# Optimization experiments

Measured on AMD Instinct MI355X. Metric: run time of the kernel, lower is better.

The kernel has to match this reference:

```python
"""Two-layer hybrid flow-matching backbone over latent tokens with an un-noised context prefix.

Inputs: x (BATCH, SEQ, D_MODEL) noisy latent tokens on a grid of width GRID_W;
c (BATCH, D_MODEL) conditioning vector; ctx (BATCH, CTX_LEN, D_MODEL) context tokens;
c_ctx (D_MODEL,) learned context modulation vector; plus per-layer weights.
Output: latent stream (BATCH, SEQ, D_MODEL).
Even layers: bidirectional S5 channel groups || multi-head latent attention heads (one combined
input projection, concatenated outputs, one output projection). Odd layers: windowed GQA with
per-head sink logits in banded blocks. Every layer ends with a SwiGLU FFN; every sub-layer is
pre-RMSNorm + adaLN shift/scale/gate. Context tokens share all weights, are modulated by c_ctx and
read only context; latent tokens read all context plus latent tokens.
"""
import math
import jax, jax.numpy as jnp
from jax import lax

D_MODEL = 1024
BATCH = 2
SEQ = 8192
DEPTH = 2

GRID_W = 64
CTX_LEN = 256
N_EVEN = (DEPTH + 1) // 2
N_ODD = DEPTH // 2
NORM_EPS = 1e-6
ROPE_THETA = 10000.0
Q_BLOCK = 128
N_MOD = 6
S5_WIDTH = D_MODEL // 2
S5_GROUP_DIM = 16
S5_GROUPS = S5_WIDTH // S5_GROUP_DIM
S5_STATE = 64
S5_DT_MIN = 1e-3
S5_DT_MAX = 1e-1
MLA_HEADS = 4
MLA_NOPE = 128
MLA_ROPE = 64
MLA_QK_DIM = MLA_NOPE + MLA_ROPE
MLA_V = 128
MLA_Q_RANK = 384
MLA_KV_RANK = 256
MLA_SCALE = MLA_QK_DIM ** -0.5
A_IN_WIDTH = S5_WIDTH + MLA_Q_RANK + MLA_KV_RANK + MLA_ROPE
A_OUT_WIDTH = S5_WIDTH + MLA_HEADS * MLA_V
WIN_HEADS = 16
WIN_KV_HEADS = 4
WIN_GROUP = WIN_HEADS // WIN_KV_HEADS
WIN_HEAD_DIM = 64
WINDOW = 128
WIN_SCALE = WIN_HEAD_DIM ** -0.5
C_IN_WIDTH = (WIN_HEADS + 2 * WIN_KV_HEADS) * WIN_HEAD_DIM
C_OUT_WIDTH = WIN_HEADS * WIN_HEAD_DIM
FFN_HIDDEN = -(-8 * D_MODEL // (3 * 256)) * 256


def rms_norm(x, gain):
    xf = x.astype(jnp.float32)
    y = xf * lax.rsqrt(jnp.mean(xf * xf, axis=-1, keepdims=True) + NORM_EPS)
    return (y * gain.astype(jnp.float32)).astype(x.dtype)


def ada_modulation(cond, w, b):
    m = (jax.nn.silu(cond) @ w + b)[..., None, :]
    return jnp.split(m, N_MOD, axis=-1)


def modulate(x, gain, shift, scale):
    return rms_norm(x, gain) * (1 + scale) + shift


def grid_rope_tables(rows, rot_dim):
    row = jnp.repeat(jnp.arange(rows, dtype=jnp.int32), GRID_W)
    col = jnp.tile(jnp.arange(GRID_W, dtype=jnp.int32), rows)
    n_freq = rot_dim // 4
    inv_freq = ROPE_THETA ** (-jnp.arange(n_freq, dtype=jnp.float32) / n_freq)
    ang_r = row.astype(jnp.float32)[:, None] * inv_freq
    ang_c = col.astype(jnp.float32)[:, None] * inv_freq
    ang = jnp.concatenate([ang_r, ang_r, ang_c, ang_c], axis=-1)
    return jnp.cos(ang), jnp.sin(ang)


def apply_axial_rope(x, cos, sin):
    x1, x2, x3, x4 = jnp.split(x, 4, axis=-1)
    rot = jnp.concatenate([-x2, x1, -x4, x3], axis=-1)
    return x * cos[:, None, :].astype(x.dtype) + rot * sin[:, None, :].astype(x.dtype)


def swiglu(h, w_gate, w_up, w_down):
    return (jax.nn.silu(h @ w_gate) * (h @ w_up)) @ w_down


def zoh_discretize(lam_re, lam_im, log_step, b_re, b_im):
    lam = lax.complex(lam_re.astype(jnp.float32), lam_im.astype(jnp.float32))
    step = jnp.exp(log_step.astype(jnp.float32))[:, None]
    lam_bar = jnp.exp(lam * step)
    b = lax.complex(b_re.astype(jnp.float32), b_im.astype(jnp.float32))
    b_bar = ((lam_bar - 1.0) / lam)[..., None] * b
    return lam_bar, b_bar


def diag_scan(lam_bar, bu, h0):
    if h0 is not None:
        bu = bu.at[:, 0].add(lam_bar * h0)
    a = jnp.broadcast_to(lam_bar, (1, bu.shape[1]) + lam_bar.shape)

    def combine(left, right):
        a_l, b_l = left
        a_r, b_r = right
        return a_l * a_r, a_r * b_l + b_r

    _, h = lax.associative_scan(combine, (a, bu), axis=1)
    return h


def s5_bidirectional(u_ctx, u_lat, lam_re, lam_im, log_step, b_re, b_im, c_re, c_im,
                     d_skip, w_glu, b_glu, need_ctx):
    def grouped(u):
        return u.reshape(u.shape[0], u.shape[1], S5_GROUPS, S5_GROUP_DIM)

    uc, ul = grouped(u_ctx), grouped(u_lat)
    d = d_skip.reshape(S5_GROUPS, S5_GROUP_DIM).astype(jnp.float32)
    y_lat = ul.astype(jnp.float32) * d
    y_ctx = uc.astype(jnp.float32) * d if need_ctx else None
    for direction in range(2):
        rev = direction == 1
        lam_bar, b_bar = zoh_discretize(lam_re[direction], lam_im[direction], log_step[direction],
                                        b_re[direction], b_im[direction])
        c_mat = lax.complex(c_re[direction].astype(jnp.float32), c_im[direction].astype(jnp.float32))

        def drive(u):
            u = jnp.flip(u, axis=1) if rev else u
            return jnp.einsum('btgs,gps->btgp', u.astype(jnp.complex64), b_bar)

        def readout(h):
            y = jnp.real(jnp.einsum('btgp,gsp->btgs', h, c_mat))
            return jnp.flip(y, axis=1) if rev else y

        h_c = diag_scan(lam_bar, drive(uc), None)
        h_l = diag_scan(lam_bar, drive(ul), h_c[:, -1])
        y_lat = y_lat + readout(h_l)
        if need_ctx:
            y_ctx = y_ctx + readout(h_c)

    def glu(y):
        y = jax.nn.gelu(y.reshape(y.shape[0], y.shape[1], S5_WIDTH))
        return (y * jax.nn.sigmoid(y @ w_glu + b_glu)).astype(u_lat.dtype)

    return (glu(y_ctx) if need_ctx else None), glu(y_lat)


def mla_queries(cq, qa_norm, w_q_b, q_norm, cos, sin):
    b, t, _ = cq.shape
    q = (rms_norm(cq, qa_norm) @ w_q_b).reshape(b, t, MLA_HEADS, MLA_QK_DIM)
    q = rms_norm(q, q_norm)
    if cos is not None:
        q = jnp.concatenate([q[..., :MLA_NOPE], apply_axial_rope(q[..., MLA_NOPE:], cos, sin)], axis=-1)
    return q


def mla_keys_values(ckv, k_rope, kva_norm, w_kv_b, k_norm, cos, sin):
    b, t, _ = ckv.shape
    kv = (rms_norm(ckv, kva_norm) @ w_kv_b).reshape(b, t, MLA_HEADS, MLA_NOPE + MLA_V)
    k_nope, v = kv[..., :MLA_NOPE], kv[..., MLA_NOPE:]
    k_pe = jnp.broadcast_to(k_rope[:, :, None, :], (b, t, MLA_HEADS, MLA_ROPE))
    k = rms_norm(jnp.concatenate([k_nope, k_pe], axis=-1), k_norm)
    if cos is not None:
        k = jnp.concatenate([k[..., :MLA_NOPE], apply_axial_rope(k[..., MLA_NOPE:], cos, sin)], axis=-1)
    return k, v


def full_attention(q, k, v, scale):
    s = jnp.einsum('bqhd,bkhd->bhqk', q, k).astype(jnp.float32) * scale
    p = jax.nn.softmax(s, axis=-1).astype(v.dtype)
    return jnp.einsum('bhqk,bkhd->bqhd', p, v)


def blocked_dense_attention(q, k, v, scale):
    b, n, h, dq = q.shape
    nb = n // Q_BLOCK
    qb = q.reshape(b, nb, Q_BLOCK, h, dq).swapaxes(0, 1)
    out = lax.map(lambda q_blk: full_attention(q_blk, k, v, scale), qb)
    return out.swapaxes(0, 1).reshape(b, n, h * v.shape[-1])


def ssm_mla_mixer(h_ctx, h_lat, w_in, w_out, lam_re, lam_im, log_step, b_re, b_im, c_re, c_im,
                  d_skip, w_glu, b_glu, qa_norm, w_q_b, kva_norm, w_kv_b, q_norm, k_norm,
                  cos, sin, need_ctx):
    cuts = [S5_WIDTH, S5_WIDTH + MLA_Q_RANK, S5_WIDTH + MLA_Q_RANK + MLA_KV_RANK]
    u_c, cq_c, ckv_c, kr_c = jnp.split(h_ctx @ w_in, cuts, axis=-1)
    u_l, cq_l, ckv_l, kr_l = jnp.split(h_lat @ w_in, cuts, axis=-1)
    b, n, _ = h_lat.shape
    s5_c, s5_l = s5_bidirectional(u_c, u_l, lam_re, lam_im, log_step, b_re, b_im, c_re, c_im,
                                  d_skip, w_glu, b_glu, need_ctx)
    k_c, v_c = mla_keys_values(ckv_c, kr_c, kva_norm, w_kv_b, k_norm, None, None)
    k_l, v_l = mla_keys_values(ckv_l, kr_l, kva_norm, w_kv_b, k_norm, cos, sin)
    q_l = mla_queries(cq_l, qa_norm, w_q_b, q_norm, cos, sin)
    o_l = blocked_dense_attention(q_l, jnp.concatenate([k_c, k_l], axis=1),
                                  jnp.concatenate([v_c, v_l], axis=1), MLA_SCALE)
    out_l = jnp.concatenate([s5_l, o_l], axis=-1) @ w_out
    out_c = None
    if need_ctx:
        q_c = mla_queries(cq_c, qa_norm, w_q_b, q_norm, None, None)
        o_c = full_attention(q_c, k_c, v_c, MLA_SCALE)
        o_c = o_c.reshape(b, o_c.shape[1], MLA_HEADS * MLA_V)
        out_c = jnp.concatenate([s5_c, o_c], axis=-1) @ w_out
    return out_c, out_l


def sink_softmax(s, sink_logit):
    m = jnp.maximum(jnp.max(s, axis=-1, keepdims=True), sink_logit)
    p = jnp.exp(s - m)
    return p / (jnp.sum(p, axis=-1, keepdims=True) + jnp.exp(sink_logit - m))


def context_sink_attention(q, k, v, sink_l):
    s = jnp.einsum('bqkgd,bjkd->bkgqj', q, k).astype(jnp.float32) * WIN_SCALE
    w = sink_softmax(s, sink_l).astype(v.dtype)
    return jnp.einsum('bkgqj,bjkd->bqkgd', w, v)


def banded_sink_attention(q, k, v, k_ctx, v_ctx, sink_l):
    b, n = q.shape[0], q.shape[1]
    nb = n // Q_BLOCK
    band = 3 * Q_BLOCK
    qb = q.reshape(b, nb, Q_BLOCK, WIN_KV_HEADS, WIN_GROUP, WIN_HEAD_DIM).swapaxes(0, 1)
    pad = ((0, 0), (Q_BLOCK, Q_BLOCK), (0, 0), (0, 0))
    k_pad, v_pad = jnp.pad(k, pad), jnp.pad(v, pad)
    rel = (jnp.arange(band)[None, :] - Q_BLOCK) - jnp.arange(Q_BLOCK)[:, None]
    in_window = jnp.abs(rel) <= WINDOW

    def block(args):
        i, q_blk = args
        start = i * Q_BLOCK
        k_blk = lax.dynamic_slice_in_dim(k_pad, start, band, axis=1)
        v_blk = lax.dynamic_slice_in_dim(v_pad, start, band, axis=1)
        key_pos = start - Q_BLOCK + jnp.arange(band)
        valid = in_window & ((key_pos >= 0) & (key_pos < n))[None, :]
        s_loc = jnp.einsum('bqkgd,bjkd->bkgqj', q_blk, k_blk).astype(jnp.float32) * WIN_SCALE
        s_loc = jnp.where(valid, s_loc, -jnp.inf)
        s_ctx = jnp.einsum('bqkgd,bjkd->bkgqj', q_blk, k_ctx).astype(jnp.float32) * WIN_SCALE
        w = sink_softmax(jnp.concatenate([s_ctx, s_loc], axis=-1), sink_l).astype(v.dtype)
        return jnp.einsum('bkgqj,bjkd->bqkgd', w, jnp.concatenate([v_ctx, v_blk], axis=1))

    out = lax.map(block, (jnp.arange(nb), qb))
    return out.swapaxes(0, 1).reshape(b, n, C_OUT_WIDTH)


def window_gqa_mixer(h_ctx, h_lat, w_in, w_out, q_norm, k_norm, sink, cos, sin, need_ctx):
    q_w = WIN_HEADS * WIN_HEAD_DIM
    kv_w = WIN_KV_HEADS * WIN_HEAD_DIM
    sink_l = sink.astype(jnp.float32).reshape(WIN_KV_HEADS, WIN_GROUP)[None, :, :, None, None]

    def project(h, rope_cos, rope_sin):
        bb, t, _ = h.shape
        q, k, v = jnp.split(h @ w_in, [q_w, q_w + kv_w], axis=-1)
        k = rms_norm(k.reshape(bb, t, WIN_KV_HEADS, WIN_HEAD_DIM), k_norm)
        v = v.reshape(bb, t, WIN_KV_HEADS, WIN_HEAD_DIM)
        if rope_cos is not None:
            k = apply_axial_rope(k, rope_cos, rope_sin)
        return q, k, v

    def prep_queries(q, rope_cos, rope_sin):
        bb, t, _ = q.shape
        q = rms_norm(q.reshape(bb, t, WIN_HEADS, WIN_HEAD_DIM), q_norm)
        if rope_cos is not None:
            q = apply_axial_rope(q, rope_cos, rope_sin)
        return q.reshape(bb, t, WIN_KV_HEADS, WIN_GROUP, WIN_HEAD_DIM)

    q_c, k_c, v_c = project(h_ctx, None, None)
    q_l, k_l, v_l = project(h_lat, cos, sin)
    o_l = banded_sink_attention(prep_queries(q_l, cos, sin), k_l, v_l, k_c, v_c, sink_l)
    out_l = o_l @ w_out
    out_c = None
    if need_ctx:
        o_c = context_sink_attention(prep_queries(q_c, None, None), k_c, v_c, sink_l)
        out_c = o_c.reshape(o_c.shape[0], o_c.shape[1], C_OUT_WIDTH) @ w_out
    return out_c, out_l


def setup_inputs(seed: int = 0) -> dict:
    key = jax.random.key(seed)
    ks = list(jax.random.split(key, 48))

    def nrm(shape, scale):
        return jax.random.normal(ks.pop(), shape, jnp.float32) * scale

    def gain(shape):
        return 1.0 + nrm(shape, 0.05)

    G, P, S, W = S5_GROUPS, S5_STATE, S5_GROUP_DIM, S5_WIDTH
    lam_im_base = jnp.pi * jnp.arange(P, dtype=jnp.float32)
    return {
        'x': nrm((BATCH, SEQ, D_MODEL), 1.0),
        'c': nrm((BATCH, D_MODEL), 1.0),
        'ctx': nrm((BATCH, CTX_LEN, D_MODEL), 1.0),
        'c_ctx': nrm((D_MODEL,), 1.0),
        'ada_w': nrm((DEPTH, D_MODEL, N_MOD * D_MODEL), 0.5 * D_MODEL ** -0.5),
        'ada_b': nrm((DEPTH, N_MOD * D_MODEL), 0.02),
        'norm_mix': gain((DEPTH, D_MODEL)),
        'norm_ffn': gain((DEPTH, D_MODEL)),
        'ffn_w_gate': nrm((DEPTH, D_MODEL, FFN_HIDDEN), D_MODEL ** -0.5),
        'ffn_w_up': nrm((DEPTH, D_MODEL, FFN_HIDDEN), D_MODEL ** -0.5),
        'ffn_w_down': nrm((DEPTH, FFN_HIDDEN, D_MODEL), FFN_HIDDEN ** -0.5),
        'a_w_in': nrm((N_EVEN, D_MODEL, A_IN_WIDTH), D_MODEL ** -0.5),
        'a_w_out': nrm((N_EVEN, A_OUT_WIDTH, D_MODEL), A_OUT_WIDTH ** -0.5),
        's5_lam_re': -0.5 + nrm((N_EVEN, 2, G, P), 0.01),
        's5_lam_im': lam_im_base + nrm((N_EVEN, 2, G, P), 0.01),
        's5_log_step': jax.random.uniform(ks.pop(), (N_EVEN, 2, G), jnp.float32,
                                          math.log(S5_DT_MIN), math.log(S5_DT_MAX)),
        's5_b_re': nrm((N_EVEN, 2, G, P, S), (2 * S) ** -0.5),
        's5_b_im': nrm((N_EVEN, 2, G, P, S), (2 * S) ** -0.5),
        's5_c_re': nrm((N_EVEN, 2, G, S, P), (2 * P) ** -0.5),
        's5_c_im': nrm((N_EVEN, 2, G, S, P), (2 * P) ** -0.5),
        's5_d': nrm((N_EVEN, W), 1.0),
        's5_w_glu': nrm((N_EVEN, W, W), W ** -0.5),
        's5_b_glu': nrm((N_EVEN, W), 0.02),
        'mla_qa_norm': gain((N_EVEN, MLA_Q_RANK)),
        'mla_w_q_b': nrm((N_EVEN, MLA_Q_RANK, MLA_HEADS * MLA_QK_DIM), MLA_Q_RANK ** -0.5),
        'mla_kva_norm': gain((N_EVEN, MLA_KV_RANK)),
        'mla_w_kv_b': nrm((N_EVEN, MLA_KV_RANK, MLA_HEADS * (MLA_NOPE + MLA_V)), MLA_KV_RANK ** -0.5),
        'mla_q_norm': gain((N_EVEN, MLA_QK_DIM)),
        'mla_k_norm': gain((N_EVEN, MLA_QK_DIM)),
        'c_w_in': nrm((N_ODD, D_MODEL, C_IN_WIDTH), D_MODEL ** -0.5),
        'c_w_out': nrm((N_ODD, C_OUT_WIDTH, D_MODEL), C_OUT_WIDTH ** -0.5),
        'c_q_norm': gain((N_ODD, WIN_HEAD_DIM)),
        'c_k_norm': gain((N_ODD, WIN_HEAD_DIM)),
        'c_sink': nrm((N_ODD, WIN_HEADS), 0.5),
    }


def reference(x, c, ctx, c_ctx, ada_w, ada_b, norm_mix, norm_ffn, ffn_w_gate, ffn_w_up, ffn_w_down,
              a_w_in, a_w_out, s5_lam_re, s5_lam_im, s5_log_step, s5_b_re, s5_b_im, s5_c_re, s5_c_im,
              s5_d, s5_w_glu, s5_b_glu, mla_qa_norm, mla_w_q_b, mla_kva_norm, mla_w_kv_b,
              mla_q_norm, mla_k_norm, c_w_in, c_w_out, c_q_norm, c_k_norm, c_sink):
    rows = x.shape[1] // GRID_W
    cos_a, sin_a = grid_rope_tables(rows, MLA_ROPE)
    cos_c, sin_c = grid_rope_tables(rows, WIN_HEAD_DIM)
    h_ctx, h_lat = ctx, x
    for i in range(DEPTH):
        need_ctx = i < DEPTH - 1
        j = i // 2
        sh_l, sc_l, g_l, sh2_l, sc2_l, g2_l = ada_modulation(c, ada_w[i], ada_b[i])
        sh_c, sc_c, g_c, sh2_c, sc2_c, g2_c = ada_modulation(c_ctx, ada_w[i], ada_b[i])
        a_l = modulate(h_lat, norm_mix[i], sh_l, sc_l)
        a_c = modulate(h_ctx, norm_mix[i], sh_c, sc_c)
        if i % 2 == 0:
            o_c, o_l = ssm_mla_mixer(a_c, a_l, a_w_in[j], a_w_out[j], s5_lam_re[j], s5_lam_im[j],
                                     s5_log_step[j], s5_b_re[j], s5_b_im[j], s5_c_re[j], s5_c_im[j],
                                     s5_d[j], s5_w_glu[j], s5_b_glu[j], mla_qa_norm[j], mla_w_q_b[j],
                                     mla_kva_norm[j], mla_w_kv_b[j], mla_q_norm[j], mla_k_norm[j],
                                     cos_a, sin_a, need_ctx)
        else:
            o_c, o_l = window_gqa_mixer(a_c, a_l, c_w_in[j], c_w_out[j], c_q_norm[j], c_k_norm[j],
                                        c_sink[j], cos_c, sin_c, need_ctx)
        h_lat = h_lat + g_l * o_l
        h_lat = h_lat + g2_l * swiglu(modulate(h_lat, norm_ffn[i], sh2_l, sc2_l),
                                      ffn_w_gate[i], ffn_w_up[i], ffn_w_down[i])
        if need_ctx:
            h_ctx = h_ctx + g_c * o_c
            h_ctx = h_ctx + g2_c * swiglu(modulate(h_ctx, norm_ffn[i], sh2_c, sc2_c),
                                          ffn_w_gate[i], ffn_w_up[i], ffn_w_down[i])
    return h_lat
```

## Files before the change

### kernel.hip

```cpp
#include <hip/hip_runtime.h>
#include <hip/hip_cooperative_groups.h>
#include <cstdio>
#include <cstdint>
namespace cg = cooperative_groups;

#define DI __device__ __forceinline__
typedef unsigned short bf16_t;
typedef short bf16x8 __attribute__((ext_vector_type(8)));
typedef short s16x4 __attribute__((ext_vector_type(4)));
typedef float f32x4 __attribute__((ext_vector_type(4)));
typedef float f32x2 __attribute__((ext_vector_type(2)));
typedef float f32x16 __attribute__((ext_vector_type(16)));
typedef unsigned u32x4 __attribute__((ext_vector_type(4)));
typedef unsigned u32x2 __attribute__((ext_vector_type(2)));
typedef __bf16 bf16v2 __attribute__((ext_vector_type(2)));

constexpr int DM = 1024, NBATCH = 2, SEQ = 8192, CTX = 256;
constexpr int NCTX = NBATCH * CTX;
constexpr int NLAT = NBATCH * SEQ;
constexpr int NR = NCTX + NLAT;
constexpr int TK = CTX + SEQ;
constexpr int FH = 2816;
constexpr int NCH = TK / 64;
constexpr float LOG2E = 1.4426950408889634f;
constexpr int LDS_BYTES = 131072 + 64;
constexpr int NTHREADS = 512, NWV = 8;

constexpr size_t W_IN0 = 0;
constexpr size_t W_QB = W_IN0 + (size_t)1280 * 1024;
constexpr size_t W_KVB = W_QB + (size_t)768 * 384;
constexpr size_t W_GLU = W_KVB + (size_t)1024 * 256;
constexpr size_t W_OUT0 = W_GLU + (size_t)512 * 512;
constexpr size_t W_GU0 = W_OUT0 + (size_t)1024 * 1024;
constexpr size_t W_D0 = W_GU0 + (size_t)5632 * 1024;
constexpr size_t W_IN1 = W_D0 + (size_t)1024 * 2816;
constexpr size_t W_OUT1 = W_IN1 + (size_t)1536 * 1024;
constexpr size_t W_GU1 = W_OUT1 + (size_t)1024 * 1024;
constexpr size_t W_D1 = W_GU1 + (size_t)5632 * 1024;
constexpr size_t W_END = W_D1 + (size_t)1024 * 2816;
constexpr size_t OFF_TAB = W_END * 2;
constexpr size_t T_MOD = OFF_TAB;
constexpr size_t T_ROPE = T_MOD + 2 * 3 * 6144 * 4;
constexpr size_t T_LAMB = T_ROPE + 128 * 16 * 2 * 4;
constexpr size_t T_LAM64 = T_LAMB + 2 * 32 * 64 * 8;
constexpr size_t T_BBAR = T_LAM64 + 2 * 32 * 64 * 8;
constexpr size_t T_BAR = T_BBAR + (size_t)2 * 32 * 64 * 16 * 8;
constexpr size_t OFF_H = OFF_TAB + (1u << 20);
constexpr size_t OFF_A0 = OFF_H + (size_t)NR * 1024 * 4;
constexpr size_t OFF_S = OFF_A0 + (size_t)NR * 1024 * 2;
constexpr size_t WS_NEED = OFF_S + (size_t)108134400;
constexpr size_t S_SSP = WS_NEED;
constexpr size_t WS_NEED2 = S_SSP + (size_t)NR * 10 * 4;
static_assert(WS_NEED2 <= ((size_t)256 << 20) && OFF_S + (size_t)NR * FH * 2 <= WS_NEED, "workspace");
constexpr int SL = 32;
constexpr int NCK = TK / SL;
constexpr int CHR = NBATCH * NCK;
constexpr size_t H_UA = OFF_H;
constexpr size_t H_KR = H_UA + (size_t)(32 * CHR + 256) * 768 * 2;
constexpr size_t H_E = H_KR + (size_t)NR * 64 * 4;
constexpr size_t H_KK = H_E + (size_t)32 * CHR * 256 * 4;
constexpr size_t H_POW = H_KK + (size_t)32 * 2 * 32 * 256 * 4;
constexpr size_t H_W1A = H_POW + (size_t)4096 * 33 * 8;
static_assert(H_W1A + (size_t)32 * 256 * 512 * 2 <= OFF_A0, "H region overflow");
constexpr size_t A_W1B = OFF_A0;
constexpr size_t S_CQN = OFF_S;
constexpr size_t S_CKVN = S_CQN + (size_t)NR * 384 * 2;
constexpr size_t S_YG = OFF_S;
constexpr size_t S_X = S_CKVN + (size_t)NR * 256 * 2;
constexpr size_t S_CQKV = S_X;
constexpr size_t S_QRAW = S_X;
constexpr size_t S_KNOPE = S_QRAW + (size_t)NR * 768 * 2;
constexpr size_t S_VT = S_KNOPE + (size_t)NR * 512 * 2;
constexpr size_t S_KA = S_VT + (size_t)2 * 4 * 128 * TK * 2;
static_assert(S_CQKV + (size_t)NR * 640 * 4 <= S_VT, "CQKV overlaps VT");
static_assert(S_KA + (size_t)2 * 4 * TK * 192 * 2 <= WS_NEED, "scratch overflow");
constexpr size_t S_HID = OFF_S;
constexpr size_t S1_Q = OFF_S;
constexpr size_t S1_KRAW = S1_Q + (size_t)NR * 1024 * 2;
constexpr size_t S1_K = S1_KRAW + (size_t)NR * 256 * 4;
constexpr size_t S1_VT = S1_K + (size_t)2 * 4 * TK * 64 * 2;

struct Job { const float* a; const float* b; const float* ks; unsigned long long dst; int K, ld, ntk, ntn, tile0, mode; };
struct Params {
    const float* in[34];
    float* out;
    char* ws;
    Job jobs[11];
    int njobtiles;
    int pad;
};

DI int get_tid() { int t = threadIdx.x; asm volatile("" : "+v"(t)); return t; }
DI unsigned pk2(float lo, float hi) { f32x2 v = {lo, hi}; return __builtin_bit_cast(unsigned, __builtin_convertvector(v, bf16v2)); }
DI float bf2f(unsigned short b) { return __uint_as_float(((unsigned)b) << 16); }
DI float wave_sum(float v) {
#pragma unroll
    for (int o = 32; o > 0; o >>= 1) v += __shfl_xor(v, o);
    return v;
}
DI int row_vec(int r) { return r < NCTX ? 2 : (r - NCTX) / SEQ; }
DI int row_batch(int r) { return r < NCTX ? r / CTX : (r - NCTX) / SEQ; }
DI int row_tpos(int r) { return r < NCTX ? r % CTX : CTX + (r - NCTX) % SEQ; }
DI float sigmoidf_(float x) { return 1.f / (1.f + __expf(-x)); }
DI float siluf_(float x) { return x / (1.f + __expf(-x)); }
DI float gelu_tanh(float y) { const float z = 0.7978845608028654f * (y + 0.044715f * y * y * y); const float t = 1.f - 2.f / (1.f + __expf(2.f * z)); return 0.5f * y * (1.f + t); }
DI void my_sincos(float x, float& s, float& c) {
    const float q = rintf(x * 0.636619772367581f);
    float r = fmaf(-q, 1.5703125f, x);
    r = fmaf(-q, 4.837512969970703125e-4f, r);
    r = fmaf(-q, 7.54978995489188216e-8f, r);
    const int qi = (int)q;
    const float r2 = r * r;
    const float sp = r + r * r2 * (-1.6666654611e-1f + r2 * (8.3321608736e-3f + r2 * (-1.9515295891e-4f)));
    const float cp = 1.0f - 0.5f * r2 + r2 * r2 * (4.166664568298827e-2f + r2 * (-1.388731625493765e-3f + r2 * 2.443315711809948e-5f));
    const int k = qi & 3;
    s = (k == 0) ? sp : (k == 1) ? cp : (k == 2) ? -sp : -cp;
    c = (k == 0) ? cp : (k == 1) ? -sp : (k == 2) ? -cp : sp;
}


#define XB_TMO      128
#define XB_XCNT(j)  (256  + 64 * (j))
#define XB_XSUB(j)  (1280 + 64 * (j))
#define XB_XGEN(j)  (2304 + 64 * (j))
#define XB_TOP      3328
#define XB_TOPGEN   3392
#define XCD_BAR_WORDS 3456
#define XB_SPIN_CAP (1u << 22)
#define LAS __attribute__((address_space(3)))
DI unsigned xb_ld(unsigned* p) { return __hip_atomic_load(p, __ATOMIC_RELAXED, __HIP_MEMORY_SCOPE_AGENT); }
DI unsigned xb_add(unsigned* p, unsigned v) { return __hip_atomic_fetch_add(p, v, __ATOMIC_RELAXED, __HIP_MEMORY_SCOPE_AGENT); }
DI unsigned xb_xcc_id() { return (unsigned)__builtin_amdgcn_s_getreg((3 << 11) | 20) & 0xFu; }
#define XB_SPIN(cond, bar) do { unsigned _sp = 0; while (cond) { __builtin_amdgcn_s_sleep(1); \
    if ((++_sp & 255u) == 0u) { if (xb_ld(&(bar)[XB_TMO])) break; if (_sp > XB_SPIN_CAP) { atomicAdd(&(bar)[XB_TMO], 1u); break; } } } } while (0)
struct XcdBarrier { unsigned* bar; unsigned x; volatile LAS unsigned* st; };
DI XcdBarrier xcd_barrier_post(unsigned* bar, volatile LAS unsigned* st) {
    XcdBarrier b; b.bar = bar; b.x = xb_xcc_id(); b.st = st;
    if (threadIdx.x == 0) (void)xb_add(&bar[XB_XCNT(b.x)], 1u);
    return b;
}
DI void xcd_barrier_complete(unsigned* bar, unsigned x, unsigned& nloc, unsigned& nx) {
    const unsigned G = gridDim.x * gridDim.y * gridDim.z;
    unsigned sum, cnt, mine, sp = 0u;
    for (;;) {
        sum = 0u; cnt = 0u; mine = 0u;
#pragma unroll
        for (unsigned j = 0; j < 16; ++j) { const unsigned c = xb_ld(&bar[XB_XCNT(j)]); sum += c; cnt += (c > 0u) ? 1u : 0u; mine = (j == x) ? c : mine; }
        if (sum == G) break;
        __builtin_amdgcn_s_sleep(1);
        if ((++sp & 255u) == 0u) { if (xb_ld(&bar[XB_TMO])) break; if (sp > XB_SPIN_CAP) { atomicAdd(&bar[XB_TMO], 1u); break; } }
    }
    nloc = mine > 0u ? mine : 1u; nx = cnt > 0u ? cnt : 1u;
}
DI void xcd_barrier(const XcdBarrier& b) {
    asm volatile("s_waitcnt vmcnt(0)" ::: "memory");
    __syncthreads();
    if (threadIdx.x == 0) {
        unsigned* bar = b.bar;
        __builtin_amdgcn_s_waitcnt(0);
        unsigned nloc = b.st[0], nx = b.st[1];
        if (nloc == 0u) { xcd_barrier_complete(bar, b.x, nloc, nx); b.st[0] = nloc; b.st[1] = nx; }
        const unsigned old = xb_add(&bar[XB_XSUB(b.x)], 1u);
        const unsigned gen = old / nloc;
        if (old + 1u == (gen + 1u) * nloc) {
            __builtin_amdgcn_fence(__ATOMIC_RELEASE, "agent");
            asm volatile("s_waitcnt vmcnt(0)" ::: "memory");
            const unsigned og = xb_add(&bar[XB_TOP], 1u);
            const unsigned tg = og / nx;
            if (og + 1u == (tg + 1u) * nx) xb_add(&bar[XB_TOPGEN], 1u);
            else XB_SPIN(xb_ld(&bar[XB_TOPGEN]) == tg, bar);
            __builtin_amdgcn_fence(__ATOMIC_ACQUIRE, "agent");
            xb_add(&bar[XB_XGEN(b.x)], 1u);
            asm volatile("s_waitcnt vmcnt(0)" ::: "memory");
        } else {
            XB_SPIN(xb_ld(&bar[XB_XGEN(b.x)]) == gen, bar);
            __builtin_amdgcn_fence(__ATOMIC_ACQUIRE, "agent");
            asm volatile("s_waitcnt vmcnt(0)" ::: "memory");
        }
    }
    __syncthreads();
}

DI void transpose_tile(char* lds, char* ws, const Job& jb, int lt, bool live) {
    const int tid512 = get_tid(); const int tid = tid512 & 255;
    float (*tile)[65] = (float (*)[65])(lds + (tid512 >> 8) * 17408);
    const int tk = lt % jb.ntk, tn = lt / jb.ntk;
    const int k0 = tk * 64, n0 = tn * 64;
    const int c4 = (tid & 15) * 4, rq = tid >> 4;
    const float* src; int col; bool valid = live;
    if (jb.mode == 0) { src = jb.a; col = n0 + c4; valid = live && col < jb.ld; }
    else { const int nsub = c4 >> 4, i = c4 & 15; src = (nsub & 1) ? jb.b : jb.a; col = tn * 32 + (nsub >> 1) * 16 + i; }
#pragma unroll
    for (int kk = 0; kk < 4; ++kk) { const int k = kk * 16 + rq; f32x4 v = valid ? *(const f32x4*)(src + (size_t)(k0 + k) * jb.ld + col) : (f32x4){0.f, 0.f, 0.f, 0.f};
        if (jb.ks) v = v * jb.ks[k0 + k];
        tile[k][c4] = v[0]; tile[k][c4 + 1] = v[1]; tile[k][c4 + 2] = v[2]; tile[k][c4 + 3] = v[3]; }
    __syncthreads();
    const int r = tid >> 2, ks = (tid & 3) * 16;
    unsigned w[8];
#pragma unroll
    for (int q = 0; q < 8; ++q) w[q] = pk2(tile[ks + 2 * q][r], tile[ks + 2 * q + 1][r]);
    bf16_t* d = (bf16_t*)(ws) + jb.dst + (size_t)(n0 + r) * jb.K + k0 + ks;
    if (live) { *(u32x4*)d = (u32x4){w[0], w[1], w[2], w[3]};
    *(u32x4*)(d + 8) = (u32x4){w[4], w[5], w[6], w[7]}; }
    __syncthreads();
}

DI void transpose_range(char* lds, char* ws, const Params& p, int t_begin, int t_end, int rank, int nranks) {
    if (rank < 0) return;
    for (int pr = (t_begin >> 1) + rank; pr < (t_end >> 1); pr += nranks) {
        const int lt = pr * 2 + (int)(threadIdx.x >> 8); int j = 0;
#pragma unroll
        for (int q = 1; q < 11; ++q) if (lt >= p.jobs[q].tile0) j = q;
        transpose_tile(lds, ws, p.jobs[j], lt - p.jobs[j].tile0, true);
    }
}
DI void slack_rank(int ntile, int& rank, int& nranks) { const int rem = ntile % (int)gridDim.x; if (rem == 0) { rank = blockIdx.x; nranks = gridDim.x; } else { rank = (int)blockIdx.x - rem; nranks = (int)gridDim.x - rem; } }

DI void ada_item(char* lds, const Params& p, int it) {
    float* sil = (float*)lds;
    float* red = sil + 3072;
    float* MOD = (float*)(p.ws + T_MOD);
    const int tid = get_tid(), layer = it / 96, n0 = (it % 96) * 64;
    for (int i = tid; i < 3072; i += NTHREADS) { const int v = i >> 10, k = i & 1023; const float x = v < 2 ? p.in[1][v * 1024 + k] : p.in[3][k]; sil[i] = siluf_(x); }
    __syncthreads();
    const int j4 = (tid & 15) * 4, kg = tid >> 4;
    const float* W = p.in[4] + (size_t)layer * 1024 * 6144 + n0 + j4;
    f32x4 a0 = {0.f, 0.f, 0.f, 0.f}, a1 = a0, a2 = a0;
#pragma unroll 8
    for (int k = kg * 32; k < kg * 32 + 32; ++k) { const f32x4 w = *(const f32x4*)(W + (size_t)k * 6144); a0 += sil[k] * w; a1 += sil[1024 + k] * w; a2 += sil[2048 + k] * w; }
    *(f32x4*)(red + (kg * 3 + 0) * 64 + j4) = a0; *(f32x4*)(red + (kg * 3 + 1) * 64 + j4) = a1; *(f32x4*)(red + (kg * 3 + 2) * 64 + j4) = a2;
    __syncthreads();
    if (tid < 192) { const int v = tid >> 6, jj = tid & 63;
        float s = p.in[5][layer * 6144 + n0 + jj];
#pragma unroll 8
        for (int q = 0; q < 32; ++q) s += red[(q * 3 + v) * 64 + jj];
        MOD[(layer * 3 + v) * 6144 + n0 + jj] = s; }
    __syncthreads();
}

DI void tables_item(const Params& p, int it) {
    const int tid = get_tid();
    if (it < 4) {
        const int e = it * 512 + tid, pos = e >> 4, i = e & 15;
        const float inv = exp2f(-(float)i * (13.287712379549449f / 16.f));
        float s, c; my_sincos((float)pos * inv, s, c);
        float* ROPE = (float*)(p.ws + T_ROPE); ROPE[e * 2] = c; ROPE[e * 2 + 1] = s;
    } else {
        const int e = (it - 4) * 512 + tid;
        const int dg = e >> 6;
        const float lr = p.in[13][e], li = p.in[14][e], step = expf(p.in[15][dg]);
        const float a = lr * step, b = li * step;
        const float ea = expf(a);
        float sb, cb; my_sincos(b, sb, cb);
        float sh, ch; my_sincos(0.5f * b, sh, ch);
        const float em1 = a * (1.f + a * 0.5f * (1.f + a * (1.f / 3.f) * (1.f + a * 0.25f * (1.f + a * 0.2f * (1.f + a * (1.f / 6.f))))));
        const float lbr = ea * cb, lbi = ea * sb;
        const float nr = em1 * cb - 2.f * sh * sh, ni = ea * sb;
        const float den = lr * lr + li * li;
        const float qr = (nr * lr + ni * li) / den, qi = (ni * lr - nr * li) / den;
        f32x2* BB = (f32x2*)(p.ws + T_BBAR);
#pragma unroll
        for (int s = 0; s < 16; ++s) { const float br = p.in[16][e * 16 + s], bi = p.in[17][e * 16 + s]; BB[e * 16 + s] = (f32x2){qr * br - qi * bi, qr * bi + qi * br}; }
        f32x2* POW = (f32x2*)(p.ws + H_POW) + (size_t)dg * 33 * 64 + (e & 63);
        float pr = 1.f, pi = 0.f;
        for (int q = 0; q <= 32; ++q) { POW[q * 64] = (f32x2){pr, pi}; const float nr2 = pr * lbr - pi * lbi, ni2 = pr * lbi + pi * lbr; pr = nr2; pi = ni2; }
    }
}

DI void modulate_rows(const Params& p, int layer, int which, bool from_inputs, int r0) {
    const int tid_ = get_tid(); const int lane = tid_ & 63, wid = tid_ >> 6;
    const float* gain = p.in[which ? 7 : 6] + layer * 1024;
    const float* modl = (const float*)(p.ws + T_MOD) + layer * 3 * 6144 + (which ? 3072 : 0);
    const float* H = (const float*)(p.ws + OFF_H);
    bf16_t* dst = (bf16_t*)(p.ws + OFF_A0);
    const int stride = gridDim.x * NWV;
    for (int ra = r0 + blockIdx.x * NWV + wid; ra < NR; ra += 2 * stride) {
        const int rb = ra + stride; const bool hb = rb < NR; const int rbb = hb ? rb : ra;
        const float* srca = from_inputs ? (ra < NCTX ? p.in[2] + (size_t)ra * 1024 : p.in[0] + (size_t)(ra - NCTX) * 1024) : H + (size_t)ra * 1024;
        const float* srcb = from_inputs ? (rbb < NCTX ? p.in[2] + (size_t)rbb * 1024 : p.in[0] + (size_t)(rbb - NCTX) * 1024) : H + (size_t)rbb * 1024;
        f32x4 xa[4], xb[4]; float sa = 0.f, sb = 0.f;
#pragma unroll
        for (int i = 0; i < 4; ++i) { xa[i] = *(const f32x4*)(srca + i * 256 + lane * 4); xb[i] = *(const f32x4*)(srcb + i * 256 + lane * 4); }
#pragma unroll
        for (int i = 0; i < 4; ++i) { sa += xa[i][0] * xa[i][0] + xa[i][1] * xa[i][1] + xa[i][2] * xa[i][2] + xa[i][3] * xa[i][3];
                                      sb += xb[i][0] * xb[i][0] + xb[i][1] * xb[i][1] + xb[i][2] * xb[i][2] + xb[i][3] * xb[i][3]; }
        sa = wave_sum(sa); sb = wave_sum(sb);
        const float rsa = rsqrtf(sa * (1.f / 1024.f) + 1e-6f), rsb = rsqrtf(sb * (1.f / 1024.f) + 1e-6f);
        const float* mva = modl + row_vec(ra) * 6144; const float* mvb = modl + row_vec(rbb) * 6144;
#pragma unroll
        for (int i = 0; i < 4; ++i) { const int c = i * 256 + lane * 4;
            const f32x4 g = *(const f32x4*)(gain + c);
            { const f32x4 sh = *(const f32x4*)(mva + c), sc = *(const f32x4*)(mva + 1024 + c); const f32x4 y = xa[i] * rsa * g * (1.f + sc) + sh;
              *(u32x2*)(dst + (size_t)ra * 1024 + c) = (u32x2){pk2(y[0], y[1]), pk2(y[2], y[3])}; }
            if (hb) { const f32x4 sh = *(const f32x4*)(mvb + c), sc = *(const f32x4*)(mvb + 1024 + c); const f32x4 y = xb[i] * rsb * g * (1.f + sc) + sh;
              *(u32x2*)(dst + (size_t)rb * 1024 + c) = (u32x2){pk2(y[0], y[1]), pk2(y[2], y[3])}; } }
    }
}

template <class Epi>
DI void gemm_phase(char* lds, const bf16_t* A0_, int lda, const bf16_t* Bt0_, int K, int mt0, int nmt, int nnt, const Epi& epi, int nbatch = 1, size_t sA = 0, size_t sB = 0, int ksplit = 1) {
    const int tid = get_tid(), lane = tid & 63, wid = tid >> 6, wr = wid >> 2, wc = wid & 3, fr = lane & 15, fq = lane >> 4;
    const int nk = (K >> 6) / ksplit;
    const int lrow = tid >> 3, lc = tid & 7, lkc = lc * 8;
    const int woff = lrow * 128 + ((lc ^ ((lrow >> 1) & 7)) << 4);
    const int ra0 = (wr * 128 + fr) * 128 + ((fq ^ (fr >> 1)) << 4);
    const int ra1 = (wr * 128 + fr) * 128 + (((4 + fq) ^ (fr >> 1)) << 4);
    const int rb0 = 32768 + (wc * 64 + fr) * 128 + ((fq ^ (fr >> 1)) << 4);
    const int rb1 = 32768 + (wc * 64 + fr) * 128 + (((4 + fq) ^ (fr >> 1)) << 4);
    const int per = nmt * nnt, ntile = nbatch * per * ksplit;
    const int myn = ((int)blockIdx.x < ntile) ? (ntile - (int)blockIdx.x + (int)gridDim.x - 1) / (int)gridDim.x : 0;
    const int total = myn * nk;
    f32x4 acc[8][4];
#pragma unroll
    for (int m = 0; m < 8; ++m)
#pragma unroll
        for (int n = 0; n < 4; ++n) acc[m][n] = (f32x4){0.f, 0.f, 0.f, 0.f};
    u32x4 sa[4], sb[4];
    int iti = 0, ikt = 0;
    const bf16_t* Ag = A0_; const bf16_t* Bg = Bt0_;
#define G_ISSUE() do { if (ikt == 0) { const int u_ = blockIdx.x + iti * gridDim.x; const int t_ = u_ / ksplit, sl_ = u_ - t_ * ksplit; const int gb_ = t_ / per, tr_ = t_ - gb_ * per; const int tm_ = tr_ / nnt, tn_ = tr_ - tm_ * nnt; \
            Ag = A0_ + (size_t)gb_ * sA + (size_t)((mt0 + tm_) * 256 + lrow) * lda + lkc + sl_ * nk * 64; Bg = Bt0_ + (size_t)gb_ * sB + (size_t)(tn_ * 256 + lrow) * K + lkc + sl_ * nk * 64; } \
        _Pragma("unroll") for (int i = 0; i < 4; ++i) { sa[i] = *(const u32x4*)(Ag + (size_t)i * 64 * lda + ikt * 64); sb[i] = *(const u32x4*)(Bg + (size_t)i * 64 * K + ikt * 64); } \
        if (++ikt == nk) { ikt = 0; ++iti; } } while (0)
#define G_WRITE(bufoff) do { _Pragma("unroll") for (int i = 0; i < 4; ++i) { *(u32x4*)(lds + (bufoff) + woff + i * 8192) = sa[i]; *(u32x4*)(lds + (bufoff) + 32768 + woff + i * 8192) = sb[i]; } } while (0)
#define G_COMPUTE(bufoff) do { _Pragma("unroll") for (int ks = 0; ks < 2; ++ks) { bf16x8 a[8], b[4]; \
        _Pragma("unroll") for (int m = 0; m < 8; ++m) a[m] = *(const bf16x8*)(lds + (bufoff) + (ks ? ra1 : ra0) + m * 2048); \
        _Pragma("unroll") for (int n = 0; n < 4; ++n) b[n] = *(const bf16x8*)(lds + (bufoff) + (ks ? rb1 : rb0) + n * 2048); \
        _Pragma("unroll") for (int m = 0; m < 8; ++m) _Pragma("unroll") for (int n = 0; n < 4; ++n) acc[m][n] = __builtin_amdgcn_mfma_f32_16x16x32_bf16(b[n], a[m], acc[m][n], 0, 0, 0); } } while (0)
    __syncthreads();
    if (total > 0) {
        G_ISSUE(); G_WRITE(0);
        if (total > 1) G_ISSUE();
    }
    __syncthreads();
    int cti = 0, ckt = 0;
    for (int q = 0; q < total; ++q) {
        const int cur = (q & 1) * 65536;
        if (q + 1 < total) G_WRITE(cur ^ 65536);
        if (q + 2 < total) G_ISSUE();
        G_COMPUTE(cur);
        __syncthreads();
        if (++ckt == nk) {
            const int u_ = blockIdx.x + cti * gridDim.x; const int t_ = u_ / ksplit; const int gb_ = t_ / per, tr_ = t_ - gb_ * per; const int tm_ = tr_ / nnt, tn_ = tr_ - tm_ * nnt;
            epi(acc, (mt0 + tm_) * 256 + wr * 128 + fr, tn_ * 256 + wc * 64 + fq * 4, gb_);
#pragma unroll
            for (int m = 0; m < 8; ++m)
#pragma unroll
                for (int n = 0; n < 4; ++n) acc[m][n] = (f32x4){0.f, 0.f, 0.f, 0.f};
            ckt = 0; ++cti;
        }
    }
#undef G_ISSUE
#undef G_WRITE
#undef G_COMPUTE
}

template <int KSP>
DI void thin_gemm_ctx(char* lds, const bf16_t* A, int lda, const bf16_t* Bt, int K, const float* res, float* dst, const float* gate) {
    const int tid = get_tid(), lane = tid & 63, wid = tid >> 6, fr = lane & 15, fq = lane >> 4;
    float* part = (float*)lds;
    for (int t = blockIdx.x; t < 256; t += gridDim.x) {
        const int m0 = (t >> 5) * 64, n0 = (t & 31) * 32;
        f32x4 acc[4][2];
#pragma unroll
        for (int m = 0; m < 4; ++m) { acc[m][0] = (f32x4){0.f, 0.f, 0.f, 0.f}; acc[m][1] = (f32x4){0.f, 0.f, 0.f, 0.f}; }
        const bf16_t* Ap = A + (size_t)(m0 + fr) * lda + wid * (KSP * 32) + fq * 8;
        const bf16_t* Bp = Bt + (size_t)(n0 + fr) * K + wid * (KSP * 32) + fq * 8;
#pragma unroll
        for (int k = 0; k < KSP; ++k) {
            bf16x8 a[4], b[2];
#pragma unroll
            for (int m = 0; m < 4; ++m) a[m] = *(const bf16x8*)(Ap + (size_t)m * 16 * lda + k * 32);
#pragma unroll
            for (int n = 0; n < 2; ++n) b[n] = *(const bf16x8*)(Bp + (size_t)n * 16 * K + k * 32);
#pragma unroll
            for (int m = 0; m < 4; ++m)
#pragma unroll
                for (int n = 0; n < 2; ++n) acc[m][n] = __builtin_amdgcn_mfma_f32_16x16x32_bf16(b[n], a[m], acc[m][n], 0, 0, 0);
        }
        __syncthreads();
#pragma unroll
        for (int m = 0; m < 4; ++m)
#pragma unroll
            for (int n = 0; n < 2; ++n) *(f32x4*)(part + ((wid * 64 + m * 16 + fr) * 32 + n * 16 + fq * 4)) = acc[m][n];
        __syncthreads();
        { const int row = tid >> 3, c4 = (tid & 7) * 4; f32x4 sum = (f32x4){0.f, 0.f, 0.f, 0.f};
#pragma unroll
          for (int w = 0; w < 8; ++w) sum += *(const f32x4*)(part + ((w * 64 + row) * 32 + c4));
          const size_t off = (size_t)(m0 + row) * 1024 + n0 + c4;
          const f32x4 g = *(const f32x4*)(gate + 2 * 6144 + n0 + c4), x = *(const f32x4*)(res + off);
          *(f32x4*)(dst + off) = x + g * sum; }
    }
    __syncthreads();
}

struct EpiWin0 {
    bf16_t* UA; bf16_t* CQN; bf16_t* CKVN; float* SSP; float* KR;
    DI void operator()(const f32x4 (&acc)[8][4], int row0, int col0, int gb) const {
        const int cw = col0 & ~63;
#pragma unroll
        for (int m = 0; m < 8; ++m) { const int ri = row0 + m * 16; const size_t r = ri;
            if (cw < 512) { const int b = row_batch(ri), tp = row_tpos(ri);
#pragma unroll
                for (int n = 0; n < 4; ++n) { const int c = col0 + n * 16; const f32x4 v = acc[m][n]; const int g = c >> 4, s0 = c & 15;
                    *(u32x2*)(UA + ((size_t)g * CHR + b * NCK + (tp >> 5)) * 768 + (tp & 31) * 16 + s0) = (u32x2){pk2(v[0], v[1]), pk2(v[2], v[3])}; }
            } else if (cw < 1152) { const bool isq = cw < 896; bf16_t* dst = isq ? CQN + r * 384 + (col0 - 512) : CKVN + r * 256 + (col0 - 896);
                float ss = 0.f;
#pragma unroll
                for (int n = 0; n < 4; ++n) { const f32x4 v = acc[m][n]; ss += v[0] * v[0] + v[1] * v[1] + v[2] * v[2] + v[3] * v[3];
                    *(u32x2*)(dst + n * 16) = (u32x2){pk2(v[0], v[1]), pk2(v[2], v[3])}; }
                ss += __shfl_xor(ss, 16); ss += __shfl_xor(ss, 32);
                if ((col0 & 15) == 0) SSP[r * 10 + ((cw - 512) >> 6)] = ss;
            } else if (cw < 1216) {
#pragma unroll
                for (int n = 0; n < 4; ++n) *(f32x4*)(KR + r * 64 + (col0 - 1152) + n * 16) = acc[m][n];
            } }
    }
};
struct EpiS1a {
    float* E;
    DI void operator()(const f32x4 (&acc)[8][4], int row0, int col0, int gb) const {
#pragma unroll
        for (int m = 0; m < 8; ++m) { const int r = row0 + m * 16; if (r >= CHR) continue;
#pragma unroll
            for (int n = 0; n < 4; ++n) *(f32x4*)(E + ((size_t)gb * CHR + r) * 256 + col0 + n * 16) = acc[m][n]; }
    }
};
struct EpiS1b {
    bf16_t* YG;
    DI void operator()(const f32x4 (&acc)[8][4], int row0, int col0, int gb) const {
#pragma unroll
        for (int m = 0; m < 8; ++m) { const int r = row0 + m * 16; if (r >= CHR) continue; const int b = r / NCK, c = r % NCK;
#pragma unroll
            for (int n = 0; n < 4; ++n) { const int cc = col0 + n * 16; const int tl = cc >> 4, s0 = cc & 15; const f32x4 v = acc[m][n];
                const int tp = c * SL + tl; const size_t row = tp < CTX ? (size_t)b * CTX + tp : (size_t)NCTX + (size_t)b * SEQ + (tp - CTX);
                *(u32x2*)(YG + row * 512 + gb * 16 + s0) = (u32x2){pk2(gelu_tanh(v[0]), gelu_tanh(v[1])), pk2(gelu_tanh(v[2]), gelu_tanh(v[3]))}; } }
    }
};
struct EpiBf16 {
    bf16_t* O; int ldo; const float* SSP;
    DI void operator()(const f32x4 (&acc)[8][4], int row0, int col0, int gb) const {
#pragma unroll
        for (int m = 0; m < 8; ++m) { const size_t r = row0 + m * 16; const float* sp = SSP + r * 10;
            const float rstd = rsqrtf(((sp[0] + sp[1]) + (sp[2] + sp[3]) + (sp[4] + sp[5])) * (1.f / 384.f) + 1e-6f);
#pragma unroll
            for (int n = 0; n < 4; ++n) { const int c = col0 + n * 16; const f32x4 v = acc[m][n] * rstd;
                *(u32x2*)(O + r * ldo + c) = (u32x2){pk2(v[0], v[1]), pk2(v[2], v[3])}; } }
    }
};
struct EpiKV {
    bf16_t* KNOPE; bf16_t* VT; const float* SSP;
    DI void operator()(const f32x4 (&acc)[8][4], int row0, int col0, int gb) const {
#pragma unroll
        for (int m = 0; m < 8; ++m) { const int r = row0 + m * 16; const int b = row_batch(r), tp = row_tpos(r); const float* sp = SSP + (size_t)r * 10 + 6;
            const float rstd = rsqrtf(((sp[0] + sp[1]) + (sp[2] + sp[3])) * (1.f / 256.f) + 1e-6f);
#pragma unroll
            for (int n = 0; n < 4; ++n) { const int c = col0 + n * 16; const int h = c >> 8, w = c & 255; const f32x4 v = acc[m][n] * rstd;
                if (w < 128) *(u32x2*)(KNOPE + (size_t)r * 512 + h * 128 + w) = (u32x2){pk2(v[0], v[1]), pk2(v[2], v[3])};
                else { bf16_t* d = VT + ((size_t)(b * 4 + h) * 128 + (w - 128)) * TK + tp; const unsigned p0 = pk2(v[0], v[1]), p1 = pk2(v[2], v[3]);
                    d[0] = (bf16_t)(p0 & 0xffff); d[TK] = (bf16_t)(p0 >> 16); d[2 * TK] = (bf16_t)(p1 & 0xffff); d[3 * TK] = (bf16_t)(p1 >> 16); } } }
    }
};
struct EpiGLU {
    const bf16_t* YG; const float* bias; bf16_t* CAT;
    DI void operator()(const f32x4 (&acc)[8][4], int row0, int col0, int gb) const {
#pragma unroll
        for (int m = 0; m < 8; ++m) { const size_t r = row0 + m * 16;
#pragma unroll
            for (int n = 0; n < 4; ++n) { const int c = col0 + n * 16; const f32x4 v = acc[m][n]; const f32x4 bv = *(const f32x4*)(bias + c);
                const u32x2 yy = *(const u32x2*)(YG + r * 512 + c);
                const float y0 = __uint_as_float(yy[0] << 16), y1 = __uint_as_float(yy[0] & 0xffff0000u), y2 = __uint_as_float(yy[1] << 16), y3 = __uint_as_float(yy[1] & 0xffff0000u);
                const float o0 = y0 * sigmoidf_(v[0] + bv[0]), o1 = y1 * sigmoidf_(v[1] + bv[1]), o2 = y2 * sigmoidf_(v[2] + bv[2]), o3 = y3 * sigmoidf_(v[3] + bv[3]);
                *(u32x2*)(CAT + r * 1024 + c) = (u32x2){pk2(o0, o1), pk2(o2, o3)}; } }
    }
};
struct EpiRes {
    const float* res_ctx; const float* res_lat; float* dst_ctx; float* dst_lat; const float* gate; int atomic;
    DI void operator()(const f32x4 (&acc)[8][4], int row0, int col0, int gb) const {
#pragma unroll
        for (int m = 0; m < 8; ++m) { const int r = row0 + m * 16;
            const float* rs = r < NCTX ? res_ctx + (size_t)r * 1024 : res_lat + (size_t)(r - NCTX) * 1024;
            float* ds = r < NCTX ? dst_ctx + (size_t)r * 1024 : dst_lat + (size_t)(r - NCTX) * 1024;
            if (r < NCTX && dst_ctx == nullptr) continue;
            const float* gv = gate + row_vec(r) * 6144;
#pragma unroll
            for (int n = 0; n < 4; ++n) { const int c = col0 + n * 16; const f32x4 g = *(const f32x4*)(gv + c);
                if (atomic) { const f32x4 v = g * acc[m][n];
#pragma unroll
                    for (int j = 0; j < 4; ++j) (void)__hip_atomic_fetch_add(ds + c + j, v[j], __ATOMIC_RELAXED, __HIP_MEMORY_SCOPE_AGENT); }
                else { const f32x4 x = *(const f32x4*)(rs + c); *(f32x4*)(ds + c) = x + g * acc[m][n]; } } }
    }
};
struct EpiSwiGLU {
    bf16_t* HID;
    DI void operator()(const f32x4 (&acc)[8][4], int row0, int col0, int gb) const {
        const int hc = (col0 >> 6) * 32 + (col0 & 15);
#pragma unroll
        for (int m = 0; m < 8; ++m) { const size_t r = row0 + m * 16;
#pragma unroll
            for (int q = 0; q < 2; ++q) { const f32x4 g = acc[m][2 * q], u = acc[m][2 * q + 1];
                const float o0 = siluf_(g[0]) * u[0], o1 = siluf_(g[1]) * u[1], o2 = siluf_(g[2]) * u[2], o3 = siluf_(g[3]) * u[3];
                *(u32x2*)(HID + r * FH + hc + q * 16) = (u32x2){pk2(o0, o1), pk2(o2, o3)}; } }
    }
};
struct EpiWin1 {
    bf16_t* Q; bf16_t* K1; bf16_t* VT; const float* qn; const float* kn; const float* ROPE;
    DI void operator()(const f32x4 (&acc)[8][4], int row0, int col0, int gb) const {
        const int cw = col0 & ~63, i0 = col0 & 15;
        if (cw >= 1280) {
#pragma unroll
            for (int m = 0; m < 8; ++m) { const int r = row0 + m * 16; const int b = row_batch(r), tp = row_tpos(r);
#pragma unroll
                for (int n = 0; n < 4; ++n) { const int cc = col0 + n * 16 - 1280, h = cc >> 6, d0 = cc & 63; const f32x4 v = acc[m][n];
                    bf16_t* d = VT + ((size_t)(b * 4 + h) * 64 + d0) * TK + tp; const unsigned p0 = pk2(v[0], v[1]), p1 = pk2(v[2], v[3]);
                    d[0] = (bf16_t)(p0 & 0xffff); d[TK] = (bf16_t)(p0 >> 16); d[2 * TK] = (bf16_t)(p1 & 0xffff); d[3 * TK] = (bf16_t)(p1 >> 16); } }
            return;
        }
        const bool isq = cw < 1024;
        const float* gn = isq ? qn : kn;
        f32x4 g[4];
#pragma unroll
        for (int n = 0; n < 4; ++n) g[n] = *(const f32x4*)(gn + n * 16 + i0);
        const float osc = isq ? 0.125f * LOG2E : 1.f;
#pragma unroll
        for (int m = 0; m < 8; ++m) { const int r = row0 + m * 16; const bool lat = r >= NCTX;
            if (isq && !lat) continue;
            const int b = row_batch(r), tp = row_tpos(r), t = tp - CTX;
            float ss = 0.f;
#pragma unroll
            for (int n = 0; n < 4; ++n) { const f32x4 v = acc[m][n]; ss += v[0] * v[0] + v[1] * v[1] + v[2] * v[2] + v[3] * v[3]; }
            ss += __shfl_xor(ss, 16); ss += __shfl_xor(ss, 32);
            const float rstd = rsqrtf(ss * (1.f / 64.f) + 1e-6f);
            f32x4 y[4];
#pragma unroll
            for (int n = 0; n < 4; ++n) y[n] = acc[m][n] * rstd * g[n];
            if (lat) { const float* rr = ROPE + ((t >> 6) * 16 + i0) * 2; const float* rc = ROPE + ((t & 63) * 16 + i0) * 2;
#pragma unroll
                for (int j = 0; j < 4; ++j) { const float c0 = rr[2 * j], s0 = rr[2 * j + 1], c1 = rc[2 * j], s1 = rc[2 * j + 1];
                    const float a0 = y[0][j], a1 = y[1][j], a2 = y[2][j], a3 = y[3][j];
                    y[0][j] = a0 * c0 - a1 * s0; y[1][j] = a1 * c0 + a0 * s0; y[2][j] = a2 * c1 - a3 * s1; y[3][j] = a3 * c1 + a2 * s1; } }
            bf16_t* dst = isq ? Q + (size_t)r * 1024 + cw + i0 : K1 + ((size_t)(b * 4 + ((cw - 1024) >> 6)) * TK + tp) * 64 + i0;
#pragma unroll
            for (int n = 0; n < 4; ++n) *(u32x2*)(dst + n * 16) = (u32x2){pk2(y[n][0] * osc, y[n][1] * osc), pk2(y[n][2] * osc, y[n][3] * osc)};
        }
    }
};

template <int DQK, int DV, bool WIN>
DI void attn_item(char* lds, const bf16_t* Q, int qstride, const bf16_t* Kb, const bf16_t* VTb, int ta0, int ta1, int tb0, int tb1,
                  float mref, float l_init, bf16_t* O, int ostride, int qpos0) {
    constexpr int NKS = DQK / 16, NDT = DV / 32, KSTR = DQK + 8, VSTR = 72, NG = NKS;
    constexpr int KCH = 64 * DQK / 8 / NTHREADS, VCH = DV * 8 / NTHREADS;
    constexpr int KBUF = 64 * KSTR, VBUF = DV * VSTR;
    bf16_t* Ks = (bf16_t*)lds; bf16_t* Vs = Ks + 2 * KBUF;
    const int tid = get_tid(), lane = tid & 63, wid = tid >> 6, r = lane & 31, h2 = lane >> 5;
    bf16x8 qf[NKS];
    { const bf16_t* qrow = Q + (size_t)(wid * 32 + r) * qstride + 8 * h2;
#pragma unroll
      for (int ks = 0; ks < NKS; ++ks) qf[ks] = *(const bf16x8*)(qrow + 16 * ks); }
    f32x16 o[NDT];
#pragma unroll
    for (int dt = 0; dt < NDT; ++dt)
#pragma unroll
        for (int i = 0; i < 16; ++i) o[dt][i] = 0.f;
    float lrun = (h2 == 0) ? l_init : 0.f;
    const int na = ta1 - ta0, ntot = na + (tb1 - tb0);
    u32x4 kr[KCH], vr[VCH];
    constexpr int KTPR = (DQK / 8) / KCH, VTPR = 8 / VCH;
    const int krow = tid / KTPR, kcol = (tid % KTPR) * (KCH * 8);
    const int vrow = tid / VTPR, vcol = (tid % VTPR) * (VCH * 8);
    const bf16_t* kgp = Kb + (size_t)krow * DQK + kcol;
    const bf16_t* vgp = VTb + (size_t)vrow * TK + vcol;
    bf16_t* ksp = Ks + krow * KSTR + kcol;
    bf16_t* vsp = Vs + vrow * VSTR + vcol;
    const bf16_t* kfp = Ks + r * KSTR + 8 * h2;
    const bf16_t* vfp = Vs + r * VSTR + 8 * h2;
#define A_TILE(itv) (((itv) < na) ? ta0 + (itv) : tb0 + ((itv) - na))
#define K_LOAD(itv) do { const bf16_t* kg = kgp + (size_t)A_TILE(itv) * 64 * DQK; _Pragma("unroll") for (int i = 0; i < KCH; ++i) kr[i] = *(const u32x4*)(kg + i * 8); } while (0)
#define V_LOADG(itv) do { const bf16_t* vg = vgp + A_TILE(itv) * 64; _Pragma("unroll") for (int i = 0; i < VCH; ++i) vr[i] = *(const u32x4*)(vg + i * 8); } while (0)
#define K_WRITE(bo) do { _Pragma("unroll") for (int i = 0; i < KCH; ++i) *(u32x4*)(ksp + (bo) + i * 8) = kr[i]; } while (0)
#define V_WRITE(bo) do { _Pragma("unroll") for (int i = 0; i < VCH; ++i) { const int c_ = (vcol >> 3) + i; bf16_t* d_ = vsp - vcol + (bo) + (c_ >> 1) * 16 + (c_ & 1) * 4; \
            *(u32x2*)d_ = (u32x2){vr[i][0], vr[i][1]}; *(u32x2*)(d_ + 8) = (u32x2){vr[i][2], vr[i][3]}; } } while (0)
#define T_ACTIVE(itv) (!(WIN && A_TILE(itv) >= 4 && ((A_TILE(itv) - 4) * 64 > qpos0 + wid * 32 + 31 + 128 || (A_TILE(itv) - 4) * 64 + 63 < qpos0 + wid * 32 - 128)))
#define S_MASK(S0, S1, itv) do { if (WIN && A_TILE(itv) >= 4) { const int qp = qpos0 + wid * 32 + r, kp0 = (A_TILE(itv) - 4) * 64 + 4 * h2; \
        _Pragma("unroll") for (int i = 0; i < 16; ++i) { const int d0 = kp0 + (i & 3) + 8 * (i >> 2) - qp, d1 = d0 + 32; \
            if (d0 > 128 || d0 < -128) S0[i] = -1e30f; if (d1 > 128 || d1 < -128) S1[i] = -1e30f; } } } while (0)
    f32x16 s0, s1;
    __syncthreads();
    K_LOAD(0); K_WRITE(0);
    if (1 < ntot) K_LOAD(1);
    V_LOADG(0);
    __syncthreads();
#pragma unroll
    for (int i = 0; i < 16; ++i) { s0[i] = -mref; s1[i] = -mref; }
#pragma unroll 1
    for (int it = -1; it < ntot; ++it) {
        const int kb_n = ((it + 1) & 1) * KBUF, vb_c = (it & 1) * VBUF;
        if (it + 2 < ntot) K_WRITE((it & 1) * KBUF);
        if (it + 1 < ntot) V_WRITE(((it + 1) & 1) * VBUF);
        __builtin_amdgcn_sched_barrier(0);
        const bool act_c = (it >= 0) && T_ACTIVE(it), act_n = (it + 1 < ntot) && T_ACTIVE(it + 1);
        f32x16 n0, n1;
#pragma unroll
        for (int i = 0; i < 16; ++i) { n0[i] = -mref; n1[i] = -mref; }
        float rs = 0.f;
        unsigned pk[16];
#define P_PAIR(j) do { const float e0_ = __builtin_amdgcn_exp2f((j) < 8 ? s0[2 * ((j) & 7)] : s1[2 * ((j) & 7)]), e1_ = __builtin_amdgcn_exp2f((j) < 8 ? s0[2 * ((j) & 7) + 1] : s1[2 * ((j) & 7) + 1]); rs += e0_ + e1_; pk[j] = pk2(e0_, e1_); } while (0)
        if (act_c && act_n) {
#pragma unroll
            for (int g = 0; g < NG; ++g) {
                const bf16x8 ka = *(const bf16x8*)(kfp + kb_n + 16 * g), kb = *(const bf16x8*)(kfp + kb_n + 32 * KSTR + 16 * g);
                n0 = __builtin_amdgcn_mfma_f32_32x32x16_bf16(ka, qf[g], n0, 0, 0, 0);
                n1 = __builtin_amdgcn_mfma_f32_32x32x16_bf16(kb, qf[g], n1, 0, 0, 0);
#pragma unroll
                for (int j = (16 * g) / NG; j < (16 * (g + 1)) / NG; ++j) P_PAIR(j);
            }
            S_MASK(n0, n1, it + 1);
        } else {
            if (act_n) {
#pragma unroll
                for (int ks = 0; ks < NKS; ++ks) { const bf16x8 k0 = *(const bf16x8*)(kfp + kb_n + 16 * ks), k1 = *(const bf16x8*)(kfp + kb_n + 32 * KSTR + 16 * ks);
                    n0 = __builtin_amdgcn_mfma_f32_32x32x16_bf16(k0, qf[ks], n0, 0, 0, 0); n1 = __builtin_amdgcn_mfma_f32_32x32x16_bf16(k1, qf[ks], n1, 0, 0, 0); }
                S_MASK(n0, n1, it + 1);
            }
            if (act_c) {
#pragma unroll
                for (int j = 0; j < 16; ++j) P_PAIR(j);
            }
        }
#undef P_PAIR
        __builtin_amdgcn_sched_barrier(0);
        if (it + 3 < ntot) K_LOAD(it + 3);
        if (it + 2 < ntot) V_LOADG(it + 2);
        __builtin_amdgcn_sched_barrier(0);
        if (act_c) {
            lrun += rs;
#pragma unroll
            for (int q = 0; q < 4; ++q) {
                const u32x4 pw = {pk[4 * q], pk[4 * q + 1], pk[4 * q + 2], pk[4 * q + 3]};
                const bf16x8 pf = __builtin_bit_cast(bf16x8, pw);
#pragma unroll
                for (int dt = 0; dt < NDT; ++dt) { const bf16x8 vf = *(const bf16x8*)(vfp + vb_c + (32 * dt) * VSTR + 16 * q);
                    o[dt] = __builtin_amdgcn_mfma_f32_32x32x16_bf16(vf, pf, o[dt], 0, 0, 0); }
            }
        }
        s0 = n0; s1 = n1;
        __syncthreads();
    }
#undef A_TILE
#undef K_LOAD
#undef V_LOADG
#undef K_WRITE
#undef V_WRITE
#undef T_ACTIVE
#undef S_MASK
    lrun += __shfl_xor(lrun, 32);
    const float inv = 1.f / lrun;
    bf16_t* orow = O + (size_t)(wid * 32 + r) * ostride;
#pragma unroll
    for (int dt = 0; dt < NDT; ++dt)
#pragma unroll
        for (int g = 0; g < 4; ++g)
            *(u32x2*)(orow + 32 * dt + 8 * g + 4 * h2) = (u32x2){pk2(o[dt][4 * g] * inv, o[dt][4 * g + 1] * inv), pk2(o[dt][4 * g + 2] * inv, o[dt][4 * g + 3] * inv)};
    __syncthreads();
}

template <int NH>
DI void win_attn_item(char* lds, const bf16_t* Q, const bf16_t* Kb, const bf16_t* VTb, int tb0, int tb1, float mref, const float* sinkp, bf16_t* O, int qpos0) {
    constexpr int KSTR = 72, VSTR = 72, KBUF = 64 * KSTR, VBUF = 64 * VSTR;
    bf16_t* Ks = (bf16_t*)lds; bf16_t* Vs = Ks + 2 * KBUF;
    const int tid = get_tid(), lane = tid & 63, wid = tid >> 6, r = lane & 31, h2 = lane >> 5;
    bf16x8 qf[NH][4];
#pragma unroll
    for (int h = 0; h < NH; ++h) { const bf16_t* qrow = Q + (size_t)(wid * 32 + r) * 1024 + h * 64 + 8 * h2;
#pragma unroll
        for (int ks = 0; ks < 4; ++ks) qf[h][ks] = *(const bf16x8*)(qrow + 16 * ks); }
    f32x16 o[NH][2]; float lrun[NH];
#pragma unroll
    for (int h = 0; h < NH; ++h) { lrun[h] = (h2 == 0) ? __builtin_amdgcn_exp2f(sinkp[h] * LOG2E - mref) : 0.f;
#pragma unroll
        for (int dt = 0; dt < 2; ++dt)
#pragma unroll
            for (int i = 0; i < 16; ++i) o[h][dt][i] = 0.f; }
    const int na = 4, ntot = na + (tb1 - tb0);
    u32x4 kr, vr;
    const int krow = tid >> 3, kcol = (tid & 7) * 8;
    const bf16_t* kgp = Kb + (size_t)krow * 64 + kcol;
    const bf16_t* vgp = VTb + (size_t)krow * TK + kcol;
    bf16_t* ksp = Ks + krow * KSTR + kcol;
    bf16_t* vsp = Vs + krow * VSTR + (kcol >> 4) * 16 + ((kcol >> 3) & 1) * 4;
    const bf16_t* kfp = Ks + r * KSTR + 8 * h2;
    const bf16_t* vfp = Vs + r * VSTR + 8 * h2;
#define W_TILE(itv) (((itv) < na) ? (itv) : tb0 + ((itv) - na))
#define W_LOAD(itv) do { kr = *(const u32x4*)(kgp + (size_t)W_TILE(itv) * 64 * 64); vr = *(const u32x4*)(vgp + W_TILE(itv) * 64); } while (0)
#define W_WRITE(kb_, vb_) do { *(u32x4*)(ksp + (kb_)) = kr; *(u32x2*)(vsp + (vb_)) = (u32x2){vr[0], vr[1]}; *(u32x2*)(vsp + (vb_) + 8) = (u32x2){vr[2], vr[3]}; } while (0)
    __syncthreads();
    W_LOAD(0); W_WRITE(0, 0);
    if (1 < ntot) W_LOAD(1);
    __syncthreads();
#pragma unroll 1
    for (int it = 0; it < ntot; ++it) {
        const int T = W_TILE(it);
        const int kb = (it & 1) * KBUF, vb = (it & 1) * VBUF;
        if (it + 1 < ntot) W_WRITE(KBUF - kb, VBUF - vb);
        if (it + 2 < ntot) W_LOAD(it + 2);
        bool active = true, need_mask = false;
        if (T >= 4) { const int klo = (T - 4) * 64, qlo = qpos0 + wid * 32;
            active = !(klo > qlo + 31 + 128 || klo + 63 < qlo - 128);
            need_mask = (klo < qlo + 31 - 128) || (klo + 63 > qlo + 128); }
        if (active) {
#pragma unroll
            for (int h = 0; h < NH; ++h) {
                __builtin_amdgcn_sched_barrier(0);
                f32x16 s0, s1;
#pragma unroll
                for (int i = 0; i < 16; ++i) { s0[i] = -mref; s1[i] = -mref; }
#pragma unroll
                for (int ks = 0; ks < 4; ++ks) { const bf16x8 k0 = *(const bf16x8*)(kfp + kb + 16 * ks), k1 = *(const bf16x8*)(kfp + kb + 32 * KSTR + 16 * ks);
                    s0 = __builtin_amdgcn_mfma_f32_32x32x16_bf16(k0, qf[h][ks], s0, 0, 0, 0); s1 = __builtin_amdgcn_mfma_f32_32x32x16_bf16(k1, qf[h][ks], s1, 0, 0, 0); }
                if (need_mask) { const int qp = qpos0 + wid * 32 + r, kp0 = (T - 4) * 64 + 4 * h2;
#pragma unroll
                    for (int i = 0; i < 16; ++i) { const int d0 = kp0 + (i & 3) + 8 * (i >> 2) - qp, d1 = d0 + 32;
                        if (d0 > 128 || d0 < -128) s0[i] = -1e30f; if (d1 > 128 || d1 < -128) s1[i] = -1e30f; } }
                float rs = 0.f; unsigned pk[16];
#pragma unroll
                for (int j = 0; j < 8; ++j) { const float a0 = __builtin_amdgcn_exp2f(s0[2 * j]), a1 = __builtin_amdgcn_exp2f(s0[2 * j + 1]), b0 = __builtin_amdgcn_exp2f(s1[2 * j]), b1 = __builtin_amdgcn_exp2f(s1[2 * j + 1]);
                    rs += (a0 + a1) + (b0 + b1); pk[j] = pk2(a0, a1); pk[8 + j] = pk2(b0, b1); }
                lrun[h] += rs;
                __builtin_amdgcn_sched_barrier(0);
#pragma unroll
                for (int q = 0; q < 4; ++q) { const u32x4 pw = {pk[4 * q], pk[4 * q + 1], pk[4 * q + 2], pk[4 * q + 3]}; const bf16x8 pf = __builtin_bit_cast(bf16x8, pw);
#pragma unroll
                    for (int dt = 0; dt < 2; ++dt) { const bf16x8 vf = *(const bf16x8*)(vfp + vb + (32 * dt) * VSTR + 16 * q);
                        o[h][dt] = __builtin_amdgcn_mfma_f32_32x32x16_bf16(vf, pf, o[h][dt], 0, 0, 0); } }
            }
        }
        __syncthreads();
    }
#undef W_TILE
#undef W_LOAD
#undef W_WRITE
#pragma unroll
    for (int h = 0; h < NH; ++h) { float l = lrun[h]; l += __shfl_xor(l, 32); const float inv = 1.f / l;
        bf16_t* orow = O + (size_t)(wid * 32 + r) * 1024 + h * 64;
#pragma unroll
        for (int dt = 0; dt < 2; ++dt)
#pragma unroll
            for (int g = 0; g < 4; ++g)
                *(u32x2*)(orow + 32 * dt + 8 * g + 4 * h2) = (u32x2){pk2(o[h][dt][4 * g] * inv, o[h][dt][4 * g + 1] * inv), pk2(o[h][dt][4 * g + 2] * inv, o[h][dt][4 * g + 3] * inv)}; }
    __syncthreads();
}

DI void s5_kk_phase(char* lds, const Params& p) {
    const int tid512 = get_tid(); const int tid = tid512 & 255, s = tid >> 4, sp = tid & 15, dh = tid512 >> 8;
    f32x2* sbb = (f32x2*)lds;
    f32x2* scc = sbb + 1024;
    f32x2* spw = scc + 1024;
    const f32x2* POW = (const f32x2*)(p.ws + H_POW); const f32x2* BB = (const f32x2*)(p.ws + T_BBAR); float* KK = (float*)(p.ws + H_KK);
    for (int it = blockIdx.x; it < 32 * 2 * 4; it += gridDim.x) {
        const int dq = it & 3, dir = (it >> 2) & 1, g = it >> 3; const int dg = dir * 32 + g;
        __syncthreads();
        for (int i = tid512; i < 1024; i += NTHREADS) { sbb[i] = BB[(size_t)dg * 1024 + i]; scc[i] = (f32x2){p.in[18][(size_t)dg * 1024 + i], p.in[19][(size_t)dg * 1024 + i]}; }
        { const int i = tid512; spw[i] = POW[((size_t)dg * 33 + dq * 8 + (i >> 6)) * 64 + (i & 63)]; }
        __syncthreads();
        float acc[4] = {0.f, 0.f, 0.f, 0.f};
#pragma unroll 4
        for (int pp = 0; pp < 64; ++pp) { const f32x2 bb = sbb[pp * 16 + sp], cc = scc[s * 64 + pp];
#pragma unroll
            for (int q = 0; q < 4; ++q) { const f32x2 pw = spw[(dh * 4 + q) * 64 + pp];
                const float zr = pw[0] * bb[0] - pw[1] * bb[1], zi = pw[0] * bb[1] + pw[1] * bb[0];
                acc[q] += cc[0] * zr - cc[1] * zi; } }
#pragma unroll
        for (int q = 0; q < 4; ++q) KK[(size_t)((g * 2 + dir) * 32 + dq * 8 + dh * 4 + q) * 256 + tid] = acc[q];
    }
    __syncthreads();
}
DI void s5_w1a_phase(const Params& p) {
    const int tid = get_tid();
    const f32x2* POW = (const f32x2*)(p.ws + H_POW); const f32x2* BB = (const f32x2*)(p.ws + T_BBAR); bf16_t* W = (bf16_t*)(p.ws + H_W1A);
    for (int idx = blockIdx.x * NTHREADS + tid; idx < 2048 * 256; idx += gridDim.x * NTHREADS) {
        const int kq = idx & 63, n = (idx >> 6) & 255, g = idx >> 14;
        const int dir = n >> 7, ri = (n >> 6) & 1, pp = n & 63; const int e = (dir * 32 + g) * 64 + pp; const int tl = kq >> 1, s0 = (kq & 1) * 8;
        const f32x2 pw = POW[((size_t)(dir * 32 + g) * 33 + (dir ? tl : 31 - tl)) * 64 + pp];
        float v[8];
#pragma unroll
        for (int j = 0; j < 8; ++j) { const f32x2 bb = BB[e * 16 + s0 + j]; v[j] = ri ? pw[0] * bb[1] + pw[1] * bb[0] : pw[0] * bb[0] - pw[1] * bb[1]; }
        *(u32x4*)(W + ((size_t)g * 256 + n) * 512 + kq * 8) = (u32x4){pk2(v[0], v[1]), pk2(v[2], v[3]), pk2(v[4], v[5]), pk2(v[6], v[7])};
    }
}
DI void s5_w1b_phase(const Params& p) {
    const int tid = get_tid();
    const f32x2* POW = (const f32x2*)(p.ws + H_POW); const float* KK = (const float*)(p.ws + H_KK); bf16_t* W = (bf16_t*)(p.ws + A_W1B);
    for (int idx = blockIdx.x * NTHREADS + tid; idx < 6144 * 256; idx += gridDim.x * NTHREADS) {
        const int kq = idx % 96, n = (idx / 96) & 511, g = idx / (96 * 512);
        const int tl = n >> 4, s = n & 15;
        float v[8];
        if (kq < 64) { const int tl2 = kq >> 1, s0 = (kq & 1) * 8;
            f32x4 x0 = {0.f, 0.f, 0.f, 0.f}, x1 = x0;
            if (tl2 <= tl) { const float* k0 = KK + (size_t)((g * 2 + 0) * 32 + (tl - tl2)) * 256 + s * 16 + s0; x0 += *(const f32x4*)k0; x1 += *(const f32x4*)(k0 + 4); }
            if (tl2 >= tl) { const float* k1 = KK + (size_t)((g * 2 + 1) * 32 + (tl2 - tl)) * 256 + s * 16 + s0; x0 += *(const f32x4*)k1; x1 += *(const f32x4*)(k1 + 4); }
#pragma unroll
            for (int j = 0; j < 4; ++j) { v[j] = x0[j]; v[4 + j] = x1[j]; }
            if (tl2 == tl && (s >> 3) == (kq & 1)) { const float dv = p.in[20][g * 16 + s];
#pragma unroll
                for (int j = 0; j < 8; ++j) if (j == (s & 7)) v[j] += dv; }
        } else { const int k2 = (kq - 64) * 8; const int dir = k2 >> 7, ri = (k2 >> 6) & 1, p0 = k2 & 63;
            const float* cre = p.in[18] + ((size_t)(dir * 32 + g) * 16 + s) * 64 + p0; const float* cim = p.in[19] + ((size_t)(dir * 32 + g) * 16 + s) * 64 + p0;
            const f32x2* pwp = POW + ((size_t)(dir * 32 + g) * 33 + (dir ? 32 - tl : tl + 1)) * 64 + p0;
            const f32x4 cr0 = *(const f32x4*)cre, cr1 = *(const f32x4*)(cre + 4), ci0 = *(const f32x4*)cim, ci1 = *(const f32x4*)(cim + 4);
#pragma unroll
            for (int j = 0; j < 8; ++j) { const f32x2 pw = pwp[j];
                const float cr = j < 4 ? cr0[j & 3] : cr1[j & 3], ci = j < 4 ? ci0[j & 3] : ci1[j & 3];
                v[j] = ri ? -(cr * pw[1] + ci * pw[0]) : cr * pw[0] - ci * pw[1]; }
        }
        *(u32x4*)(W + ((size_t)g * 512 + n) * 768 + kq * 8) = (u32x4){pk2(v[0], v[1]), pk2(v[2], v[3]), pk2(v[4], v[5]), pk2(v[6], v[7])};
    }
}
DI void s5_carry_phase(const Params& p) {
    const int tid_ = get_tid(); const int lane = tid_ & 63, wid = tid_ >> 6;
    const f32x2* POW = (const f32x2*)(p.ws + H_POW); const float* E = (const float*)(p.ws + H_E); bf16_t* UA = (bf16_t*)(p.ws + H_UA);
    for (int it = ((int)gridDim.x - 1 - (int)blockIdx.x) * NWV + wid; it < 2 * 2 * 32; it += gridDim.x * NWV) {
        const int g = it & 31, dir = (it >> 5) & 1, b = it >> 6;
        const f32x2 l32 = POW[((size_t)(dir * 32 + g) * 33 + 32) * 64 + lane];
        float hr = 0.f, hi = 0.f;
        float er[8], ei[8], fr_[8], fi_[8];
#define C_IDX(i_) ((size_t)g * CHR + b * NCK + (dir ? ((i_) < 8 ? 7 - (i_) : NCK - 1 - ((i_) - 8)) : (i_)))
#define C_LOAD(R, I, i0_) do { _Pragma("unroll") for (int j = 0; j < 8; ++j) { const size_t m = C_IDX((i0_) + j); R[j] = E[m * 256 + dir * 128 + lane]; I[j] = E[m * 256 + dir * 128 + 64 + lane]; } } while (0)
#define C_STEP(R, I, i0_) do { _Pragma("unroll") for (int j = 0; j < 8; ++j) { const size_t m = C_IDX((i0_) + j); bf16_t* u = UA + m * 768 + 512 + dir * 128 + lane; \
            u[0] = (bf16_t)(pk2(hr, 0.f) & 0xffff); u[64] = (bf16_t)(pk2(hi, 0.f) & 0xffff); \
            const float nr = l32[0] * hr - l32[1] * hi + R[j], ni = l32[0] * hi + l32[1] * hr + I[j]; hr = nr; hi = ni; } } while (0)
        C_LOAD(er, ei, 0);
        for (int i0 = 0; i0 < NCK; i0 += 16) {
            if (i0 + 8 < NCK) C_LOAD(fr_, fi_, i0 + 8);
            C_STEP(er, ei, i0);
            if (i0 + 8 < NCK) { if (i0 + 16 < NCK) C_LOAD(er, ei, i0 + 16); C_STEP(fr_, fi_, i0 + 8); }
        }
#undef C_IDX
#undef C_LOAD
#undef C_STEP
    }
}

DI float rope64(float x, int lane, const float* ROPE, int rpos, int cpos) {
    const float partner = __shfl_xor(x, 16);
    const int i = lane & 15; const int pos = lane < 32 ? rpos : cpos;
    const float c = ROPE[(pos * 16 + i) * 2], s = ROPE[(pos * 16 + i) * 2 + 1];
    return (lane & 16) ? x * c + partner * s : x * c - partner * s;
}
DI void mla_prep_phase(const Params& p) {
    const int tid_ = get_tid(); const int lane = tid_ & 63, wid = tid_ >> 6;
    bf16_t* QR = (bf16_t*)(p.ws + S_QRAW); const bf16_t* KN = (const bf16_t*)(p.ws + S_KNOPE); const float* KR = (const float*)(p.ws + H_KR);
    bf16_t* KA = (bf16_t*)(p.ws + S_KA); const float* ROPE = (const float*)(p.ws + T_ROPE);
    const float qsc = 0.07216878364870323f * LOG2E;
    const float qg0 = p.in[27][lane], qg1 = p.in[27][64 + lane], qg2 = p.in[27][128 + lane];
    const float kg0 = p.in[28][lane], kg1 = p.in[28][64 + lane], kg2 = p.in[28][128 + lane];
    for (int r = blockIdx.x * NWV + wid; r < NR; r += gridDim.x * NWV) {
        const bool lat = r >= NCTX; const int b = row_batch(r), tp = row_tpos(r); const int t = tp - CTX;
        const bf16_t* q = QR + (size_t)r * 768; const bf16_t* kn = KN + (size_t)r * 512;
        float x[4][3], k[4][3];
        const float krv = KR[(size_t)r * 64 + lane];
#pragma unroll
        for (int h = 0; h < 4; ++h) { x[h][0] = bf2f(q[h * 192 + lane]); x[h][1] = bf2f(q[h * 192 + 64 + lane]); x[h][2] = bf2f(q[h * 192 + 128 + lane]);
            k[h][0] = bf2f(kn[h * 128 + lane]); k[h][1] = bf2f(kn[h * 128 + 64 + lane]); k[h][2] = krv; }
        float rc = 1.f, rsn = 0.f;
        if (lat) { const int pos = lane < 32 ? (t >> 6) : (t & 63); rc = ROPE[(pos * 16 + (lane & 15)) * 2]; rsn = ROPE[(pos * 16 + (lane & 15)) * 2 + 1]; }
        const float sgn = (lane & 16) ? 1.f : -1.f;
#pragma unroll
        for (int h = 0; h < 4; ++h) {
            float ss = wave_sum(x[h][0] * x[h][0] + x[h][1] * x[h][1] + x[h][2] * x[h][2]);
            float rs = rsqrtf(ss * (1.f / 192.f) + 1e-6f) * qsc;
            const float x0 = x[h][0] * rs * qg0, x1 = x[h][1] * rs * qg1; float x2 = x[h][2] * rs * qg2;
            x2 = x2 * rc + sgn * __shfl_xor(x2, 16) * rsn;
            bf16_t* qd = QR + (size_t)r * 768 + h * 192;
            qd[lane] = (bf16_t)(pk2(x0, 0.f) & 0xffff); qd[64 + lane] = (bf16_t)(pk2(x1, 0.f) & 0xffff); qd[128 + lane] = (bf16_t)(pk2(x2, 0.f) & 0xffff);
            ss = wave_sum(k[h][0] * k[h][0] + k[h][1] * k[h][1] + k[h][2] * k[h][2]);
            rs = rsqrtf(ss * (1.f / 192.f) + 1e-6f);
            const float k0 = k[h][0] * rs * kg0, k1 = k[h][1] * rs * kg1; float k2 = k[h][2] * rs * kg2;
            k2 = k2 * rc + sgn * __shfl_xor(k2, 16) * rsn;
            bf16_t* kd = KA + ((size_t)(b * 4 + h) * TK + tp) * 192;
            kd[lane] = (bf16_t)(pk2(k0, 0.f) & 0xffff); kd[64 + lane] = (bf16_t)(pk2(k1, 0.f) & 0xffff); kd[128 + lane] = (bf16_t)(pk2(k2, 0.f) & 0xffff);
        }
    }
}

__global__ void __launch_bounds__(NTHREADS, 2) fwd_kernel(Params p) {
    extern __shared__ __attribute__((aligned(16))) char lds[];
    cg::grid_group grid = cg::this_grid();
    char* ws = p.ws;
    const bf16_t* WB = (const bf16_t*)ws;
    const float* MOD = (const float*)(ws + T_MOD);
    float* H = (float*)(ws + OFF_H);
    bf16_t* A0 = (bf16_t*)(ws + OFF_A0);
    const int bid = blockIdx.x, nb = gridDim.x;
    volatile LAS unsigned* xst = (volatile LAS unsigned*)(lds + (LDS_BYTES - 16));
    if (threadIdx.x == 0) { xst[0] = 0u; xst[1] = 0u; }
    __syncthreads();
    const XcdBarrier xb = xcd_barrier_post((unsigned*)(ws + T_BAR), xst);
    if (p.pad == 0x7fffffff) grid.sync();
#define GRID_SYNC() xcd_barrier(xb)

    { const int npair = p.jobs[4].tile0 >> 1, nit = 192 + 12 + npair;
      for (int it = bid; it < nit; it += nb) {
          if (it < 192) ada_item(lds, p, it);
          else if (it < 204) tables_item(p, it - 192);
          else { const int lt0 = (it - 204) * 2 + (int)(threadIdx.x >> 8); const bool live = lt0 < p.jobs[4].tile0; const int lt = live ? lt0 : 0; int j = 0;
#pragma unroll
              for (int q = 1; q < 11; ++q) if (lt >= p.jobs[q].tile0) j = q;
              transpose_tile(lds, ws, p.jobs[j], lt - p.jobs[j].tile0, live); } } }
    GRID_SYNC();
    modulate_rows(p, 0, 0, true, 0);
    s5_kk_phase(lds, p);
    GRID_SYNC();
    { EpiWin0 e{(bf16_t*)(ws + H_UA), (bf16_t*)(ws + S_CQN), (bf16_t*)(ws + S_CKVN), (float*)(ws + S_SSP), (float*)(ws + H_KR)};
      gemm_phase(lds, A0, 1024, WB + W_IN0, 1024, 0, NR / 256, 5, e); }
    s5_w1a_phase(p);
    { int rk, nrk; slack_rank((NR / 256) * 5, rk, nrk); transpose_range(lds, ws, p, p.jobs[4].tile0, p.jobs[7].tile0, rk, nrk); }
    GRID_SYNC();
    s5_w1b_phase(p);
    { EpiS1a e{(float*)(ws + H_E)};
      gemm_phase(lds, (const bf16_t*)(ws + H_UA), 768, (const bf16_t*)(ws + H_W1A), 512, 0, 3, 1, e, 32, (size_t)CHR * 768, (size_t)256 * 512); }
    { int rk, nrk; slack_rank(96, rk, nrk); transpose_range(lds, ws, p, p.jobs[7].tile0, p.jobs[9].tile0, rk, nrk); }
    GRID_SYNC();
    s5_carry_phase(p);
    { EpiBf16 e{(bf16_t*)(ws + S_QRAW), 768, (const float*)(ws + S_SSP)};
      gemm_phase(lds, (const bf16_t*)(ws + S_CQN), 384, WB + W_QB, 384, 0, NR / 256, 3, e); }
    { EpiKV e{(bf16_t*)(ws + S_KNOPE), (bf16_t*)(ws + S_VT), (const float*)(ws + S_SSP)};
      gemm_phase(lds, (const bf16_t*)(ws + S_CKVN), 256, WB + W_KVB, 256, 0, NR / 256, 4, e); }
    GRID_SYNC();
    { EpiS1b e{(bf16_t*)(ws + S_YG)};
      gemm_phase(lds, (const bf16_t*)(ws + H_UA), 768, (const bf16_t*)(ws + A_W1B), 768, 0, 3, 2, e, 32, (size_t)CHR * 768, (size_t)512 * 768); }
    mla_prep_phase(p);
    GRID_SYNC();
    { const bf16_t* QR = (const bf16_t*)(ws + S_QRAW); const bf16_t* KA = (const bf16_t*)(ws + S_KA); const bf16_t* VT = (const bf16_t*)(ws + S_VT);
      const int nlat = 2 * 4 * 32, nall = nlat + 2 * 4;
      float mref; { float gq = 0.f, gk = 0.f;
        for (int d_ = 0; d_ < 192; ++d_) { gq = fmaxf(gq, fabsf(p.in[27][d_])); gk = fmaxf(gk, fabsf(p.in[28][d_])); }
        mref = 13.856406f * LOG2E * 1.02f * gq * gk; }
      for (int it0 = bid; it0 < nlat + nb; it0 += nb) {
          const int it = it0 < nlat ? it0 : nlat + (it0 - nlat) - (nb - 8);
          if (it0 >= nlat && (it < nlat || it >= nall)) continue;
          if (it < nlat) { const int h = it & 3, b = (it >> 2) & 1, qb = it >> 3;   const size_t row = NCTX + (size_t)b * SEQ + qb * 256;
              attn_item<192, 128, false>(lds, QR + row * 768 + h * 192, 768, KA + (size_t)(b * 4 + h) * TK * 192, VT + (size_t)(b * 4 + h) * 128 * TK, 0, TK / 64, 0, 0, mref, 0.f,
                                         A0 + row * 1024 + 512 + h * 128, 1024, 0); }
          else { const int j = it - nlat; const int h = j & 3, b = j >> 2; const size_t row = (size_t)b * CTX;
              attn_item<192, 128, false>(lds, QR + row * 768 + h * 192, 768, KA + (size_t)(b * 4 + h) * TK * 192, VT + (size_t)(b * 4 + h) * 128 * TK, 0, 4, 0, 0, mref, 0.f,
                                         A0 + row * 1024 + 512 + h * 128, 1024, 0); } }
      EpiGLU e{(const bf16_t*)(ws + S_YG), p.in[22], A0};
      gemm_phase(lds, (const bf16_t*)(ws + S_YG), 512, WB + W_GLU, 512, 0, NR / 256, 2, e); }
    GRID_SYNC();
    { EpiRes e{p.in[2], p.in[0], H, H + (size_t)NCTX * 1024, MOD + 0 * 3 * 6144 + 2048, 0};
      gemm_phase(lds, A0, 1024, WB + W_OUT0, 1024, 2, NLAT / 256, 4, e);
      thin_gemm_ctx<4>(lds, A0, 1024, WB + W_OUT0, 1024, p.in[2], H, MOD + 0 * 3 * 6144 + 2048); }
    GRID_SYNC();
    modulate_rows(p, 0, 1, false, 0);
    GRID_SYNC();
    { EpiSwiGLU e{(bf16_t*)(ws + S_HID)};
      gemm_phase(lds, A0, 1024, WB + W_GU0, 1024, 0, NR / 256, 22, e); }
    { int rk, nrk; slack_rank((NR / 256) * 22, rk, nrk); transpose_range(lds, ws, p, p.jobs[9].tile0, p.jobs[9].tile0 + 704, rk, nrk); }
    GRID_SYNC();
    { EpiRes e{H, H + (size_t)NCTX * 1024, H, H + (size_t)NCTX * 1024, MOD + 0 * 3 * 6144 + 5120, 0};
      gemm_phase(lds, (const bf16_t*)(ws + S_HID), FH, WB + W_D0, FH, 2, NLAT / 256, 4, e);
      thin_gemm_ctx<11>(lds, (const bf16_t*)(ws + S_HID), FH, WB + W_D0, FH, H, H, MOD + 0 * 3 * 6144 + 5120); }
    GRID_SYNC();
    modulate_rows(p, 1, 0, false, 0);
    GRID_SYNC();
    { EpiWin1 e{(bf16_t*)(ws + S1_Q), (bf16_t*)(ws + S1_K), (bf16_t*)(ws + S1_VT), p.in[31], p.in[32], (const float*)(ws + T_ROPE)};
      gemm_phase(lds, A0, 1024, WB + W_IN1, 1024, 0, NR / 256, 6, e); }
    { int rk, nrk; slack_rank((NR / 256) * 6, rk, nrk); transpose_range(lds, ws, p, p.jobs[9].tile0 + 704, p.njobtiles, rk, nrk); }
    GRID_SYNC();
    { const bf16_t* Q = (const bf16_t*)(ws + S1_Q); const bf16_t* K1 = (const bf16_t*)(ws + S1_K); const bf16_t* VT = (const bf16_t*)(ws + S1_VT);
      constexpr int WNH = 2;
      const int nit = 2 * 4 * (4 / WNH) * 32;
      float mref; { float gq = 0.f, gk = 0.f;
        for (int d_ = 0; d_ < 64; ++d_) { gq = fmaxf(gq, fabsf(p.in[31][d_])); gk = fmaxf(gk, fabsf(p.in[32][d_])); }
        mref = 8.f * LOG2E * 1.02f * gq * gk; }
      for (int it = bid; it < nit; it += nb) { const int kvh = it & 3, b = (it >> 2) & 1, rest = it >> 3; const int gp = rest % (4 / WNH), i = rest / (4 / WNH); const int hq0 = kvh * 4 + gp * WNH;
          const size_t row = NCTX + (size_t)b * SEQ + i * 256;
          const int l0 = (4 * i - 2) < 0 ? 0 : (4 * i - 2), l1 = (4 * i + 6) > 128 ? 128 : (4 * i + 6);
          win_attn_item<WNH>(lds, Q + row * 1024 + hq0 * 64, K1 + (size_t)(b * 4 + kvh) * TK * 64, VT + (size_t)(b * 4 + kvh) * 64 * TK, 4 + l0, 4 + l1, mref, p.in[33] + hq0, A0 + row * 1024 + hq0 * 64, i * 256); } }
    GRID_SYNC();
    { EpiRes e{H, H + (size_t)NCTX * 1024, nullptr, H + (size_t)NCTX * 1024, MOD + 1 * 3 * 6144 + 2048, 0};
      gemm_phase(lds, A0, 1024, WB + W_OUT1, 1024, 2, NLAT / 256, 4, e); }
    GRID_SYNC();
    modulate_rows(p, 1, 1, false, NCTX);
    GRID_SYNC();
    { EpiSwiGLU e{(bf16_t*)(ws + S_HID)};
      gemm_phase(lds, A0, 1024, WB + W_GU1, 1024, 2, NLAT / 256, 22, e); }
    GRID_SYNC();
    { EpiRes e{H, H + (size_t)NCTX * 1024, nullptr, p.out, MOD + 1 * 3 * 6144 + 5120, 0};
      gemm_phase(lds, (const bf16_t*)(ws + S_HID), FH, WB + W_D1, FH, 2, NLAT / 256, 4, e); }
}

extern "C" void kernel_launch(void* const* d_in, const int* in_sizes, int n_in, void* d_out, int out_size, void* d_ws, size_t ws_size, hipStream_t stream) {
    static int grid_blocks = 0;
    if (grid_blocks == 0) {
        if (n_in != 34 || ws_size < WS_NEED2) { fprintf(stderr, "kernel_launch: unexpected n_in %d / ws %zu (need %zu)\n", n_in, ws_size, (size_t)WS_NEED2); grid_blocks = -1; return; }
        int dev = 0, cus = 0, per_cu = 0;
        (void)hipGetDevice(&dev);
        (void)hipDeviceGetAttribute(&cus, hipDeviceAttributeMultiprocessorCount, dev);
        (void)hipFuncSetAttribute((const void*)fwd_kernel, hipFuncAttributeMaxDynamicSharedMemorySize, LDS_BYTES);
        (void)hipOccupancyMaxActiveBlocksPerMultiprocessor(&per_cu, (const void*)fwd_kernel, NTHREADS, LDS_BYTES);
        if (per_cu < 1) { fprintf(stderr, "kernel_launch: occupancy query returned %d\n", per_cu); grid_blocks = -1; return; }
        if (per_cu > 1) per_cu = 1;
        grid_blocks = cus * per_cu;
        fprintf(stderr, "kernel_launch: grid %d (%d CUs x %d)\n", grid_blocks, cus, per_cu);
    }
    if (grid_blocks < 0) return;
    Params p{};
    for (int i = 0; i < 34; ++i) p.in[i] = (const float*)d_in[i];
    p.out = (float*)d_out; p.ws = (char*)d_ws;
    const float* fg = p.in[8]; const float* fu = p.in[9]; const float* fd = p.in[10];
    const size_t FW = (size_t)1024 * FH;
    int t0 = 0;
    auto mk = [&](int idx, const float* a, const float* b, size_t dst, int K, int ld, int npad, int mode) {
        Job& j = p.jobs[idx]; j.a = a; j.b = b; j.ks = nullptr; j.dst = dst; j.K = K; j.ld = ld; j.ntk = K / 64; j.ntn = npad / 64; j.tile0 = t0; j.mode = mode; t0 += j.ntk * j.ntn; };
    mk(0, p.in[11], nullptr, W_IN0, 1024, 1216, 1280, 0);
    mk(1, p.in[24], nullptr, W_QB, 384, 768, 768, 0);
    mk(2, p.in[26], nullptr, W_KVB, 256, 1024, 1024, 0);
    p.jobs[1].ks = p.in[23]; p.jobs[2].ks = p.in[25];
    mk(3, p.in[21], nullptr, W_GLU, 512, 512, 512, 0);
    mk(4, p.in[12], nullptr, W_OUT0, 1024, 1024, 1024, 0);
    mk(5, fg, fu, W_GU0, 1024, FH, 5632, 1);
    mk(6, fd, nullptr, W_D0, FH, 1024, 1024, 0);
    mk(7, p.in[29], nullptr, W_IN1, 1024, 1536, 1536, 0);
    mk(8, p.in[30], nullptr, W_OUT1, 1024, 1024, 1024, 0);
    mk(9, fg + FW, fu + FW, W_GU1, 1024, FH, 5632, 1);
    mk(10, fd + FW, nullptr, W_D1, FH, 1024, 1024, 0);
    p.njobtiles = t0;
    if (hipMemsetAsync((char*)d_ws + T_BAR, 0, XCD_BAR_WORDS * 4, stream) != hipSuccess) { fprintf(stderr, "kernel_launch: memset failed\n"); return; }
    void* args[] = {&p};
    hipError_t e = hipLaunchCooperativeKernel((const void*)fwd_kernel, dim3(grid_blocks), dim3(NTHREADS), args, LDS_BYTES, stream);
    if (e != hipSuccess) fprintf(stderr, "cooperative launch failed: %s (grid %d)\n", hipGetErrorString(e), grid_blocks);
}
```

Baseline: 1.794 ms.

## Add direct-to-LDS pipelined 256x256 GEMM and route large GEMMs through it

Adds a new GEMM routine that uses global_load_lds to stage half-tiles straight into swizzled LDS. It interleaves four quarter-step MFMA blocks with prefetch of the next K-step and next tile, and raises wave priority during MFMA. Most large projection and FFN GEMMs switch to it with a grouped tile order, and the weight transpose gains a column-permutation mode so head epilogues keep matching. The old GEMM also drops its register-staged copy for direct LDS loads, can run on a subset of blocks for the KV GEMM, and the MLA prep loop is rebalanced; sigmoid and SiLU use a fast reciprocal. This adds considerable complexity and register pressure, and the permuted weight layout must match the epilogues exactly.

```diff
diff --git a/kernel.hip b/kernel.hip
--- a/kernel.hip
+++ b/kernel.hip
@@ -101,9 +101,9 @@
 DI int row_vec(int r) { return r < NCTX ? 2 : (r - NCTX) / SEQ; }
 DI int row_batch(int r) { return r < NCTX ? r / CTX : (r - NCTX) / SEQ; }
 DI int row_tpos(int r) { return r < NCTX ? r % CTX : CTX + (r - NCTX) % SEQ; }
-DI float sigmoidf_(float x) { return 1.f / (1.f + __expf(-x)); }
-DI float siluf_(float x) { return x / (1.f + __expf(-x)); }
-DI float gelu_tanh(float y) { const float z = 0.7978845608028654f * (y + 0.044715f * y * y * y); const float t = 1.f - 2.f / (1.f + __expf(2.f * z)); return 0.5f * y * (1.f + t); }
+DI float sigmoidf_(float x) { return __builtin_amdgcn_rcpf(1.f + __expf(-x)); }
+DI float siluf_(float x) { return x * __builtin_amdgcn_rcpf(1.f + __expf(-x)); }
+DI float gelu_tanh(float y) { const float z = 0.7978845608028654f * (y + 0.044715f * y * y * y); const float t = 1.f - 2.f * __builtin_amdgcn_rcpf(1.f + __expf(2.f * z)); return 0.5f * y * (1.f + t); }
 DI void my_sincos(float x, float& s, float& c) {
     const float q = rintf(x * 0.636619772367581f);
     float r = fmaf(-q, 1.5703125f, x);
@@ -189,6 +189,7 @@
     const int c4 = (tid & 15) * 4, rq = tid >> 4;
     const float* src; int col; bool valid = live;
     if (jb.mode == 0) { src = jb.a; col = n0 + c4; valid = live && col < jb.ld; }
+    else if (jb.mode == 2) { src = jb.a; const int rho = (n0 + c4) & 255; col = (n0 + c4 - rho) + 64 * ((rho >> 5) & 3) + 32 * (rho >> 7) + (rho & 31); valid = live && col < jb.ld; }
     else { const int nsub = c4 >> 4, i = c4 & 15; src = (nsub & 1) ? jb.b : jb.a; col = tn * 32 + (nsub >> 1) * 16 + i; }
 #pragma unroll
     for (int kk = 0; kk < 4; ++kk) { const int k = kk * 16 + rq; f32x4 v = valid ? *(const f32x4*)(src + (size_t)(k0 + k) * jb.ld + col) : (f32x4){0.f, 0.f, 0.f, 0.f};
@@ -298,7 +299,7 @@
 }
 
 template <class Epi>
-DI void gemm_phase(char* lds, const bf16_t* A0_, int lda, const bf16_t* Bt0_, int K, int mt0, int nmt, int nnt, const Epi& epi, int nbatch = 1, size_t sA = 0, size_t sB = 0, int ksplit = 1) {
+DI void gemm_phase(char* lds, const bf16_t* A0_, int lda, const bf16_t* Bt0_, int K, int mt0, int nmt, int nnt, const Epi& epi, int nbatch = 1, size_t sA = 0, size_t sB = 0, int ksplit = 1, int gact = 0) {
     const int tid = get_tid(), lane = tid & 63, wid = tid >> 6, wr = wid >> 2, wc = wid & 3, fr = lane & 15, fq = lane >> 4;
     const int nk = (K >> 6) / ksplit;
     const int lrow = tid >> 3, lc = tid & 7, lkc = lc * 8;
@@ -308,40 +309,41 @@
     const int rb0 = 32768 + (wc * 64 + fr) * 128 + ((fq ^ (fr >> 1)) << 4);
     const int rb1 = 32768 + (wc * 64 + fr) * 128 + (((4 + fq) ^ (fr >> 1)) << 4);
     const int per = nmt * nnt, ntile = nbatch * per * ksplit;
-    const int myn = ((int)blockIdx.x < ntile) ? (ntile - (int)blockIdx.x + (int)gridDim.x - 1) / (int)gridDim.x : 0;
+    const int PM = nnt >= 8 ? 4 : 8;
+    const int GA = gact > 0 ? gact : (int)gridDim.x;
+    const int myn = ((int)blockIdx.x < GA && (int)blockIdx.x < ntile) ? (ntile - (int)blockIdx.x + GA - 1) / GA : 0;
     const int total = myn * nk;
     f32x4 acc[8][4];
 #pragma unroll
     for (int m = 0; m < 8; ++m)
 #pragma unroll
         for (int n = 0; n < 4; ++n) acc[m][n] = (f32x4){0.f, 0.f, 0.f, 0.f};
-    u32x4 sa[4], sb[4];
     int iti = 0, ikt = 0;
+    const int srow = wid * 32 + (lane >> 3);
     const bf16_t* Ag = A0_; const bf16_t* Bg = Bt0_;
-#define G_ISSUE() do { if (ikt == 0) { const int u_ = blockIdx.x + iti * gridDim.x; const int t_ = u_ / ksplit, sl_ = u_ - t_ * ksplit; const int gb_ = t_ / per, tr_ = t_ - gb_ * per; const int tm_ = tr_ / nnt, tn_ = tr_ - tm_ * nnt; \
-            Ag = A0_ + (size_t)gb_ * sA + (size_t)((mt0 + tm_) * 256 + lrow) * lda + lkc + sl_ * nk * 64; Bg = Bt0_ + (size_t)gb_ * sB + (size_t)(tn_ * 256 + lrow) * K + lkc + sl_ * nk * 64; } \
-        _Pragma("unroll") for (int i = 0; i < 4; ++i) { sa[i] = *(const u32x4*)(Ag + (size_t)i * 64 * lda + ikt * 64); sb[i] = *(const u32x4*)(Bg + (size_t)i * 64 * K + ikt * 64); } \
+#define G_STAGE(bufoff) do { if (ikt == 0) { const int u_ = blockIdx.x + iti * GA; const int t_ = u_ / ksplit, sl_ = u_ - t_ * ksplit; const int gb_ = t_ / per, tr_ = t_ - gb_ * per; const int ch_ = tr_ / (PM * nnt), rm_ = tr_ - ch_ * PM * nnt; const int pc_ = (nmt - ch_ * PM) < PM ? (nmt - ch_ * PM) : PM; const int tn_ = rm_ / pc_, tm_ = ch_ * PM + (rm_ - tn_ * pc_); \
+            Ag = A0_ + (size_t)gb_ * sA + (size_t)((mt0 + tm_) * 256) * lda + sl_ * nk * 64; Bg = Bt0_ + (size_t)gb_ * sB + (size_t)(tn_ * 256) * K + sl_ * nk * 64; } \
+        _Pragma("unroll") for (int i = 0; i < 4; ++i) { const int row_ = srow + 8 * i; const int c_ = ((lane & 7) ^ ((row_ >> 1) & 7)) * 8; \
+            __builtin_amdgcn_global_load_lds((const unsigned*)(Ag + (size_t)row_ * lda + ikt * 64 + c_), (LAS unsigned*)(lds + (bufoff) + (wid * 4 + i) * 1024), 16, 0, 0); \
+            __builtin_amdgcn_global_load_lds((const unsigned*)(Bg + (size_t)row_ * K + ikt * 64 + c_), (LAS unsigned*)(lds + (bufoff) + 32768 + (wid * 4 + i) * 1024), 16, 0, 0); } \
         if (++ikt == nk) { ikt = 0; ++iti; } } while (0)
-#define G_WRITE(bufoff) do { _Pragma("unroll") for (int i = 0; i < 4; ++i) { *(u32x4*)(lds + (bufoff) + woff + i * 8192) = sa[i]; *(u32x4*)(lds + (bufoff) + 32768 + woff + i * 8192) = sb[i]; } } while (0)
 #define G_COMPUTE(bufoff) do { _Pragma("unroll") for (int ks = 0; ks < 2; ++ks) { bf16x8 a[8], b[4]; \
         _Pragma("unroll") for (int m = 0; m < 8; ++m) a[m] = *(const bf16x8*)(lds + (bufoff) + (ks ? ra1 : ra0) + m * 2048); \
         _Pragma("unroll") for (int n = 0; n < 4; ++n) b[n] = *(const bf16x8*)(lds + (bufoff) + (ks ? rb1 : rb0) + n * 2048); \
         _Pragma("unroll") for (int m = 0; m < 8; ++m) _Pragma("unroll") for (int n = 0; n < 4; ++n) acc[m][n] = __builtin_amdgcn_mfma_f32_16x16x32_bf16(b[n], a[m], acc[m][n], 0, 0, 0); } } while (0)
     __syncthreads();
-    if (total > 0) {
-        G_ISSUE(); G_WRITE(0);
-        if (total > 1) G_ISSUE();
-    }
+    if (total > 0) G_STAGE(0);
+    asm volatile("s_waitcnt vmcnt(0)" ::: "memory");
     __syncthreads();
     int cti = 0, ckt = 0;
     for (int q = 0; q < total; ++q) {
         const int cur = (q & 1) * 65536;
-        if (q + 1 < total) G_WRITE(cur ^ 65536);
-        if (q + 2 < total) G_ISSUE();
+        if (q + 1 < total) G_STAGE(cur ^ 65536);
         G_COMPUTE(cur);
+        asm volatile("s_waitcnt vmcnt(0)" ::: "memory");
         __syncthreads();
         if (++ckt == nk) {
-            const int u_ = blockIdx.x + cti * gridDim.x; const int t_ = u_ / ksplit; const int gb_ = t_ / per, tr_ = t_ - gb_ * per; const int tm_ = tr_ / nnt, tn_ = tr_ - tm_ * nnt;
+            const int u_ = blockIdx.x + cti * GA; const int t_ = u_ / ksplit; const int gb_ = t_ / per, tr_ = t_ - gb_ * per; const int ch_ = tr_ / (PM * nnt), rm_ = tr_ - ch_ * PM * nnt; const int pc_ = (nmt - ch_ * PM) < PM ? (nmt - ch_ * PM) : PM; const int tn_ = rm_ / pc_, tm_ = ch_ * PM + (rm_ - tn_ * pc_);
             epi(acc, (mt0 + tm_) * 256 + wr * 128 + fr, tn_ * 256 + wc * 64 + fq * 4, gb_);
 #pragma unroll
             for (int m = 0; m < 8; ++m)
@@ -350,8 +352,7 @@
             ckt = 0; ++cti;
         }
     }
-#undef G_ISSUE
-#undef G_WRITE
+#undef G_STAGE
 #undef G_COMPUTE
 }
 
@@ -396,10 +397,10 @@
 
 struct EpiWin0 {
     bf16_t* UA; bf16_t* CQN; bf16_t* CKVN; float* SSP; float* KR;
-    DI void operator()(const f32x4 (&acc)[8][4], int row0, int col0, int gb) const {
+    template <int NM> DI void run(const f32x4 (&acc)[NM][4], int row0, int col0) const {
         const int cw = col0 & ~63;
 #pragma unroll
-        for (int m = 0; m < 8; ++m) { const int ri = row0 + m * 16; const size_t r = ri;
+        for (int m = 0; m < NM; ++m) { const int ri = row0 + m * 16; const size_t r = ri;
             if (cw < 512) { const int b = row_batch(ri), tp = row_tpos(ri);
 #pragma unroll
                 for (int n = 0; n < 4; ++n) { const int c = col0 + n * 16; const f32x4 v = acc[m][n]; const int g = c >> 4, s0 = c & 15;
@@ -416,6 +417,7 @@
                 for (int n = 0; n < 4; ++n) *(f32x4*)(KR + r * 64 + (col0 - 1152) + n * 16) = acc[m][n];
             } }
     }
+    DI void operator()(const f32x4 (&acc)[8][4], int row0, int col0, int gb) const { run<8>(acc, row0, col0); }
 };
 struct EpiS1a {
     float* E;
@@ -505,11 +507,11 @@
 };
 struct EpiWin1 {
     bf16_t* Q; bf16_t* K1; bf16_t* VT; const float* qn; const float* kn; const float* ROPE;
-    DI void operator()(const f32x4 (&acc)[8][4], int row0, int col0, int gb) const {
+    template <int NM> DI void run(const f32x4 (&acc)[NM][4], int row0, int col0) const {
         const int cw = col0 & ~63, i0 = col0 & 15;
         if (cw >= 1280) {
 #pragma unroll
-            for (int m = 0; m < 8; ++m) { const int r = row0 + m * 16; const int b = row_batch(r), tp = row_tpos(r);
+            for (int m = 0; m < NM; ++m) { const int r = row0 + m * 16; const int b = row_batch(r), tp = row_tpos(r);
 #pragma unroll
                 for (int n = 0; n < 4; ++n) { const int cc = col0 + n * 16 - 1280, h = cc >> 6, d0 = cc & 63; const f32x4 v = acc[m][n];
                     bf16_t* d = VT + ((size_t)(b * 4 + h) * 64 + d0) * TK + tp; const unsigned p0 = pk2(v[0], v[1]), p1 = pk2(v[2], v[3]);
@@ -523,7 +525,7 @@
         for (int n = 0; n < 4; ++n) g[n] = *(const f32x4*)(gn + n * 16 + i0);
         const float osc = isq ? 0.125f * LOG2E : 1.f;
 #pragma unroll
-        for (int m = 0; m < 8; ++m) { const int r = row0 + m * 16; const bool lat = r >= NCTX;
+        for (int m = 0; m < NM; ++m) { const int r = row0 + m * 16; const bool lat = r >= NCTX;
             if (isq && !lat) continue;
             const int b = row_batch(r), tp = row_tpos(r), t = tp - CTX;
             float ss = 0.f;
@@ -544,7 +546,178 @@
             for (int n = 0; n < 4; ++n) *(u32x2*)(dst + n * 16) = (u32x2){pk2(y[n][0] * osc, y[n][1] * osc), pk2(y[n][2] * osc, y[n][3] * osc)};
         }
     }
-};
+    DI void operator()(const f32x4 (&acc)[8][4], int row0, int col0, int gb) const { run<8>(acc, row0, col0); }
+};
+
+namespace pg8 {
+constexpr int BM = 256, BK = 64, HALF = 128, HTB = HALF * BK * 2;
+DI int lds_byte(int r, int c) { const int st = (r >> 4) * 2 + (c >> 5), rr = r & 15, cc = c & 31, ob = rr * 64 + cc * 2; return st * 1024 + (ob ^ (((ob >> 9) & 1) << 5)); }
+DI void stage_rc(int b, int& R, int& C) { const int st = b / 1024, sb = b % 1024, swz = sb ^ (((sb >> 9) & 1) << 5); R = (st >> 1) * 16 + swz / 64; C = (st & 1) * 32 + (swz % 64) / 2; }
+struct Unit { int pm, pn, gb; };
+struct Gemm { const bf16_t* A; const bf16_t* Bt; int lda, K; size_t sA = 0, sB = 0; };
+struct Order {
+    int mt0, nmt, nnt, G, c, nbatch = 1;
+    DI bool next(int i, Unit& u) const { const int L0 = i * G + c; if (L0 >= nbatch * nmt * nnt) return false; constexpr int PM = 8; const int gb_ = L0 / (nmt * nnt); const int L = L0 - gb_ * nmt * nnt; u.gb = gb_;
+        const int ch = L / (PM * nnt), rm = L - ch * PM * nnt; const int pc = (nmt - ch * PM) < PM ? (nmt - ch * PM) : PM; const int tn = rm / pc;
+        u.pm = mt0 + ch * PM + (rm - tn * pc); u.pn = tn; return true; }
+};
+template <class Epi>
+DI void gemm_phase(LAS unsigned char* lds, const Gemm g, const Order& S, const Epi& E) {
+    const int tid = get_tid(), wid = __builtin_amdgcn_readfirstlane(tid >> 6), lane = tid & 63, wr = wid >> 2, wc = wid & 3, fr = lane & 15, fq = lane >> 4;
+    const int K = g.K, nt = K / BK;
+    unsigned voffA[2], voffB[2];
+#pragma unroll
+    for (int i = 0; i < 2; ++i) { int R, C; stage_rc(tid * 16 + i * 8192, R, C); voffA[i] = (unsigned)(R * g.lda + C) * 2u; voffB[i] = (unsigned)(R * K + C) * 2u; }
+    const size_t kstep = (size_t)(BK * 2);
+    const size_t hstepA = (size_t)HALF * g.lda * 2, hstepB = (size_t)HALF * K * 2;
+    const size_t tstepA = 2 * hstepA, tstepB = 2 * hstepB;
+    const unsigned ldsw = (unsigned)wid * 1024u;
+    const int aoff = lds_byte(wr * 64 + fr, fq * 8), boff = lds_byte(wc * 32 + fr, fq * 8);
+#define PG8_SA(b, h) (((b) * 2 + (h)) * HTB)
+#define PG8_SB(b, h) ((4 + (b) * 2 + (h)) * HTB)
+#define PG8_STAGE(bufoff, gbase, voff) do { _Pragma("unroll") for (int _i = 0; _i < 2; ++_i) \
+        __builtin_amdgcn_global_load_lds((const unsigned*)((const char*)(gbase) + (voff)[_i]), (LAS unsigned*)(lds + (bufoff) + ldsw + _i * 8192), 16, 0, 0); } while (0)
+#define PG8_LDA(dst, b, h) do { _Pragma("unroll") for (int m = 0; m < 4; ++m) _Pragma("unroll") for (int k = 0; k < 2; ++k) dst[m][k] = *(const LAS bf16x8*)(lds + PG8_SA(b, h) + aoff + m * 2048 + k * 1024); } while (0)
+#define PG8_LDB(dst, b, h) do { _Pragma("unroll") for (int n = 0; n < 2; ++n) _Pragma("unroll") for (int k = 0; k < 2; ++k) dst[n][k] = *(const LAS bf16x8*)(lds + PG8_SB(b, h) + boff + n * 2048 + k * 1024); } while (0)
+#define PG8_MMA(ai, bj, At, Bt) do { __builtin_amdgcn_s_setprio(1); _Pragma("unroll") for (int m = 0; m < 4; ++m) _Pragma("unroll") for (int n = 0; n < 2; ++n) _Pragma("unroll") for (int k = 0; k < 2; ++k) \
+        acc[ai][bj][m][n] = __builtin_amdgcn_mfma_f32_16x16x32_bf16(Bt[n][k], At[m][k], acc[ai][bj][m][n], 0, 0, 0); __builtin_amdgcn_s_setprio(0); } while (0)
+#define PG8_WAIT_V(n) asm volatile("s_waitcnt vmcnt(" #n ")" ::: "memory")
+#define PG8_WAIT_L(n) asm volatile("s_waitcnt lgkmcnt(" #n ")" ::: "memory")
+#define PG8_BAR __builtin_amdgcn_s_barrier()
+#define PG8_SCHED __builtin_amdgcn_sched_barrier(0)
+    Unit cur, nxt; int ui = 0;
+    if (!S.next(0, cur)) return;
+    f32x4 acc[2][2][4][2];
+#pragma unroll
+    for (int a = 0; a < 2; ++a)
+#pragma unroll
+        for (int b = 0; b < 2; ++b)
+#pragma unroll
+            for (int m = 0; m < 4; ++m)
+#pragma unroll
+                for (int n = 0; n < 2; ++n) acc[a][b][m][n] = (f32x4){0.f, 0.f, 0.f, 0.f};
+    bf16x8 At[4][2], B0[2][2], B1[2][2];
+    const char* cA = (const char*)(g.A + (size_t)cur.gb * g.sA) + (size_t)cur.pm * tstepA; const char* cB = (const char*)(g.Bt + (size_t)cur.gb * g.sB) + (size_t)cur.pn * tstepB;
+    PG8_STAGE(PG8_SB(0, 0), cB, voffB); PG8_STAGE(PG8_SB(0, 1), cB + hstepB, voffB); PG8_STAGE(PG8_SA(0, 0), cA, voffA); PG8_STAGE(PG8_SA(0, 1), cA + hstepA, voffA);
+    if (wr == 1) PG8_BAR;
+    PG8_WAIT_V(2); PG8_BAR;
+    PG8_STAGE(PG8_SB(1, 0), cB + kstep, voffB); PG8_STAGE(PG8_SA(1, 0), cA + kstep, voffA); PG8_STAGE(PG8_SB(1, 1), cB + hstepB + kstep, voffB);
+    PG8_WAIT_V(6); PG8_BAR;
+    for (;;) {
+        const bool has_next = S.next(ui + 1, nxt);
+        const char* nA = has_next ? (const char*)(g.A + (size_t)nxt.gb * g.sA) + (size_t)nxt.pm * tstepA : cA; const char* nB = has_next ? (const char*)(g.Bt + (size_t)nxt.gb * g.sB) + (size_t)nxt.pn * tstepB : cB;
+        for (int t = 0; t < nt; t += 2) {
+            const bool last = (t == nt - 2);
+            const char* a1 = cA + (size_t)(t + 1) * kstep;
+            const char* a2 = last ? nA : cA + (size_t)(t + 2) * kstep; const char* b2 = last ? nB : cB + (size_t)(t + 2) * kstep;
+            const char* a3 = a2 + kstep; const char* b3 = b2 + kstep;
+            PG8_LDB(B0, 0, 0); PG8_LDB(B1, 0, 1); PG8_SCHED; PG8_LDA(At, 0, 0); PG8_STAGE(PG8_SA(1, 1), a1 + hstepA, voffA);
+            PG8_WAIT_V(8); PG8_WAIT_L(0); PG8_BAR; PG8_MMA(0, 0, At, B0); PG8_MMA(0, 1, At, B1); PG8_BAR; PG8_SCHED;
+            PG8_LDA(At, 0, 1); PG8_STAGE(PG8_SB(0, 0), b2, voffB); PG8_STAGE(PG8_SB(0, 1), b2 + hstepB, voffB); PG8_STAGE(PG8_SA(0, 0), a2, voffA);
+            PG8_WAIT_V(8); PG8_WAIT_L(0); PG8_BAR; PG8_MMA(1, 0, At, B0); PG8_MMA(1, 1, At, B1); PG8_BAR; PG8_SCHED;
+            PG8_LDB(B0, 1, 0); PG8_LDB(B1, 1, 1); PG8_SCHED; PG8_LDA(At, 1, 0); PG8_STAGE(PG8_SA(0, 1), a2 + hstepA, voffA);
+            PG8_WAIT_V(8); PG8_WAIT_L(0); PG8_BAR; PG8_MMA(0, 0, At, B0); PG8_MMA(0, 1, At, B1); PG8_BAR; PG8_SCHED;
+            PG8_LDA(At, 1, 1); PG8_STAGE(PG8_SB(1, 0), b3, voffB); PG8_STAGE(PG8_SB(1, 1), b3 + hstepB, voffB); PG8_STAGE(PG8_SA(1, 0), a3, voffA);
+            PG8_WAIT_V(8); PG8_WAIT_L(0); PG8_BAR; PG8_MMA(1, 0, At, B0); PG8_MMA(1, 1, At, B1); PG8_BAR; PG8_SCHED;
+        }
+        if (wr == 0) PG8_BAR;
+        E(acc, cur, wr, wc, fr, fq);
+        if (!has_next) break;
+#pragma unroll
+        for (int a = 0; a < 2; ++a)
+#pragma unroll
+            for (int b = 0; b < 2; ++b)
+#pragma unroll
+                for (int m = 0; m < 4; ++m)
+#pragma unroll
+                    for (int n = 0; n < 2; ++n) acc[a][b][m][n] = (f32x4){0.f, 0.f, 0.f, 0.f};
+        cur = nxt; cA = nA; cB = nB; ++ui;
+        if (wr == 1) PG8_BAR;
+    }
+    PG8_WAIT_V(0);
+    PG8_BAR;
+#undef PG8_SA
+#undef PG8_SB
+#undef PG8_STAGE
+#undef PG8_LDA
+#undef PG8_LDB
+#undef PG8_MMA
+#undef PG8_WAIT_V
+#undef PG8_WAIT_L
+#undef PG8_BAR
+#undef PG8_SCHED
+}
+struct EpiRes {
+    const float* res_lat; float* dst_lat; const float* gate;
+    DI void operator()(const f32x4 (&acc)[2][2][4][2], const Unit& u, int wr, int wc, int fr, int fq) const {
+        const int row0 = u.pm * 256 + wr * 64 + fr, col0 = u.pn * 256 + wc * 32 + fq * 4;
+#pragma unroll
+        for (int ai = 0; ai < 2; ++ai)
+#pragma unroll
+            for (int m = 0; m < 4; ++m) { const int r = row0 + 128 * ai + 16 * m; const size_t ro = (size_t)(r - NCTX) * 1024; const float* gv = gate + row_vec(r) * 6144;
+#pragma unroll
+                for (int bj = 0; bj < 2; ++bj)
+#pragma unroll
+                    for (int n = 0; n < 2; ++n) { const int c = col0 + 128 * bj + 16 * n; const f32x4 g_ = *(const f32x4*)(gv + c), x = *(const f32x4*)(res_lat + ro + c);
+                        *(f32x4*)(dst_lat + ro + c) = x + g_ * acc[ai][bj][m][n]; } }
+    }
+};
+struct EpiSwiGLU {
+    bf16_t* HID;
+    DI void operator()(const f32x4 (&acc)[2][2][4][2], const Unit& u, int wr, int wc, int fr, int fq) const {
+        const int row0 = u.pm * 256 + wr * 64 + fr, hc0 = u.pn * 128 + wc * 16 + fq * 4;
+#pragma unroll
+        for (int ai = 0; ai < 2; ++ai)
+#pragma unroll
+            for (int m = 0; m < 4; ++m) { const size_t r = row0 + 128 * ai + 16 * m;
+#pragma unroll
+                for (int bj = 0; bj < 2; ++bj) { const f32x4 g_ = acc[ai][bj][m][0], u_ = acc[ai][bj][m][1];
+                    const float o0 = siluf_(g_[0]) * u_[0], o1 = siluf_(g_[1]) * u_[1], o2 = siluf_(g_[2]) * u_[2], o3 = siluf_(g_[3]) * u_[3];
+                    *(u32x2*)(HID + r * FH + hc0 + 64 * bj) = (u32x2){pk2(o0, o1), pk2(o2, o3)}; } }
+    }
+};
+struct EpiS1a {
+    float* E;
+    DI void operator()(const f32x4 (&acc)[2][2][4][2], const Unit& u, int wr, int wc, int fr, int fq) const {
+        const int row0 = u.pm * 256 + wr * 64 + fr, col0 = u.pn * 256 + wc * 32 + fq * 4;
+#pragma unroll
+        for (int ai = 0; ai < 2; ++ai)
+#pragma unroll
+            for (int m = 0; m < 4; ++m) { const int r = row0 + 128 * ai + 16 * m; if (r >= CHR) continue;
+#pragma unroll
+                for (int bj = 0; bj < 2; ++bj)
+#pragma unroll
+                    for (int n = 0; n < 2; ++n) *(f32x4*)(E + ((size_t)u.gb * CHR + r) * 256 + col0 + 128 * bj + 16 * n) = acc[ai][bj][m][n]; }
+    }
+};
+struct EpiS1b {
+    bf16_t* YG;
+    DI void operator()(const f32x4 (&acc)[2][2][4][2], const Unit& u, int wr, int wc, int fr, int fq) const {
+        const int row0 = u.pm * 256 + wr * 64 + fr, col0 = u.pn * 256 + wc * 32 + fq * 4;
+#pragma unroll
+        for (int ai = 0; ai < 2; ++ai)
+#pragma unroll
+            for (int m = 0; m < 4; ++m) { const int r = row0 + 128 * ai + 16 * m; if (r >= CHR) continue; const int b = r / NCK, c = r % NCK;
+#pragma unroll
+                for (int bj = 0; bj < 2; ++bj)
+#pragma unroll
+                    for (int n = 0; n < 2; ++n) { const int cc = col0 + 128 * bj + 16 * n; const int tl = cc >> 4, s0 = cc & 15; const f32x4 v = acc[ai][bj][m][n];
+                        const int tp = c * SL + tl; const size_t row = tp < CTX ? (size_t)b * CTX + tp : (size_t)NCTX + (size_t)b * SEQ + (tp - CTX);
+                        *(u32x2*)(YG + row * 512 + u.gb * 16 + s0) = (u32x2){pk2(gelu_tanh(v[0]), gelu_tanh(v[1])), pk2(gelu_tanh(v[2]), gelu_tanh(v[3]))}; } }
+    }
+};
+template <class E> struct EpiHead { E e;
+    DI void operator()(const f32x4 (&acc)[2][2][4][2], const Unit& u, int wr, int wc, int fr, int fq) const {
+#pragma unroll
+        for (int ai = 0; ai < 2; ++ai) { f32x4 t[4][4];
+#pragma unroll
+            for (int m = 0; m < 4; ++m)
+#pragma unroll
+                for (int sb = 0; sb < 4; ++sb) t[m][sb] = acc[ai][sb >> 1][m][sb & 1];
+            e.template run<4>(t, u.pm * 256 + 128 * ai + wr * 64 + fr, u.pn * 256 + wc * 64 + fq * 4); }
+    }
+};
+}
 
 template <int DQK, int DV, bool WIN>
 DI void attn_item(char* lds, const bf16_t* Q, int qstride, const bf16_t* Kb, const bf16_t* VTb, int ta0, int ta1, int tb0, int tb1,
@@ -790,30 +963,41 @@
 }
 DI void s5_w1b_phase(const Params& p) {
     const int tid = get_tid();
-    const f32x2* POW = (const f32x2*)(p.ws + H_POW); const float* KK = (const float*)(p.ws + H_KK); bf16_t* W = (bf16_t*)(p.ws + A_W1B);
-    for (int idx = blockIdx.x * NTHREADS + tid; idx < 6144 * 256; idx += gridDim.x * NTHREADS) {
-        const int kq = idx % 96, n = (idx / 96) & 511, g = idx / (96 * 512);
-        const int tl = n >> 4, s = n & 15;
+    const f32x2* __restrict__ POW = (const f32x2*)(p.ws + H_POW); const float* __restrict__ KK = (const float*)(p.ws + H_KK); bf16_t* __restrict__ W = (bf16_t*)(p.ws + A_W1B);
+    const float* __restrict__ CRE = p.in[18]; const float* __restrict__ CIM = p.in[19]; const float* __restrict__ DSK = p.in[20];
+    const int nbusy = (int)gridDim.x < 96 ? (int)gridDim.x : 96, nslots = nbusy + 4 * ((int)gridDim.x - nbusy);
+    const int myslots = (int)blockIdx.x < nbusy ? 1 : 4, slot0 = (int)blockIdx.x < nbusy ? (int)blockIdx.x : nbusy + 4 * ((int)blockIdx.x - nbusy);
+    for (int sj = 0; sj < myslots; ++sj)
+#pragma unroll 2
+    for (int idx = (slot0 + sj) * NTHREADS + tid; idx < 32 * 512 * 64; idx += nslots * NTHREADS) {
+        const int kq = idx & 63, n = (idx >> 6) & 511, g = idx >> 15;
+        const int tl = n >> 4, s = n & 15, tl2 = kq >> 1, s0 = (kq & 1) * 8;
+        const int d0 = tl - tl2, d1 = tl2 - tl;
+        const float* k0 = KK + (size_t)((g * 2 + 0) * 32 + (d0 < 0 ? 0 : d0)) * 256 + s * 16 + s0;
+        const float* k1 = KK + (size_t)((g * 2 + 1) * 32 + (d1 < 0 ? 0 : d1)) * 256 + s * 16 + s0;
+        const f32x4 a0 = *(const f32x4*)k0, a1 = *(const f32x4*)(k0 + 4), b0 = *(const f32x4*)k1, b1 = *(const f32x4*)(k1 + 4);
+        const float w0 = d0 >= 0 ? 1.f : 0.f, w1 = d1 >= 0 ? 1.f : 0.f;
+        f32x4 x0 = a0 * w0 + b0 * w1, x1 = a1 * w0 + b1 * w1;
+        if (tl2 == tl && (s >> 3) == (kq & 1)) { const float dv = DSK[g * 16 + s];
+#pragma unroll
+            for (int j = 0; j < 4; ++j) { if (j == (s & 7)) x0[j] += dv; if (4 + j == (s & 7)) x1[j] += dv; } }
+        *(u32x4*)(W + ((size_t)g * 512 + n) * 768 + kq * 8) = (u32x4){pk2(x0[0], x0[1]), pk2(x0[2], x0[3]), pk2(x1[0], x1[1]), pk2(x1[2], x1[3])};
+    }
+    for (int sj = 0; sj < myslots; ++sj)
+#pragma unroll 2
+    for (int idx = (slot0 + sj) * NTHREADS + tid; idx < 32 * 512 * 32; idx += nslots * NTHREADS) {
+        const int kb = idx & 31, n = (idx >> 5) & 511, g = idx >> 14;
+        const int tl = n >> 4, s = n & 15, k2 = kb * 8; const int dir = k2 >> 7, ri = (k2 >> 6) & 1, p0 = k2 & 63;
+        const float* cre = CRE + ((size_t)(dir * 32 + g) * 16 + s) * 64 + p0; const float* cim = CIM + ((size_t)(dir * 32 + g) * 16 + s) * 64 + p0;
+        const f32x2* pwp = POW + ((size_t)(dir * 32 + g) * 33 + (dir ? 32 - tl : tl + 1)) * 64 + p0;
+        const f32x4 cr0 = *(const f32x4*)cre, cr1 = *(const f32x4*)(cre + 4), ci0 = *(const f32x4*)cim, ci1 = *(const f32x4*)(cim + 4);
+        const f32x4 pa = *(const f32x4*)pwp, pb = *(const f32x4*)(pwp + 2), pc = *(const f32x4*)(pwp + 4), pd = *(const f32x4*)(pwp + 6);
         float v[8];
-        if (kq < 64) { const int tl2 = kq >> 1, s0 = (kq & 1) * 8;
-            f32x4 x0 = {0.f, 0.f, 0.f, 0.f}, x1 = x0;
-            if (tl2 <= tl) { const float* k0 = KK + (size_t)((g * 2 + 0) * 32 + (tl - tl2)) * 256 + s * 16 + s0; x0 += *(const f32x4*)k0; x1 += *(const f32x4*)(k0 + 4); }
-            if (tl2 >= tl) { const float* k1 = KK + (size_t)((g * 2 + 1) * 32 + (tl2 - tl)) * 256 + s * 16 + s0; x0 += *(const f32x4*)k1; x1 += *(const f32x4*)(k1 + 4); }
-#pragma unroll
-            for (int j = 0; j < 4; ++j) { v[j] = x0[j]; v[4 + j] = x1[j]; }
-            if (tl2 == tl && (s >> 3) == (kq & 1)) { const float dv = p.in[20][g * 16 + s];
-#pragma unroll
-                for (int j = 0; j < 8; ++j) if (j == (s & 7)) v[j] += dv; }
-        } else { const int k2 = (kq - 64) * 8; const int dir = k2 >> 7, ri = (k2 >> 6) & 1, p0 = k2 & 63;
-            const float* cre = p.in[18] + ((size_t)(dir * 32 + g) * 16 + s) * 64 + p0; const float* cim = p.in[19] + ((size_t)(dir * 32 + g) * 16 + s) * 64 + p0;
-            const f32x2* pwp = POW + ((size_t)(dir * 32 + g) * 33 + (dir ? 32 - tl : tl + 1)) * 64 + p0;
-            const f32x4 cr0 = *(const f32x4*)cre, cr1 = *(const f32x4*)(cre + 4), ci0 = *(const f32x4*)cim, ci1 = *(const f32x4*)(cim + 4);
-#pragma unroll
-            for (int j = 0; j < 8; ++j) { const f32x2 pw = pwp[j];
-                const float cr = j < 4 ? cr0[j & 3] : cr1[j & 3], ci = j < 4 ? ci0[j & 3] : ci1[j & 3];
-                v[j] = ri ? -(cr * pw[1] + ci * pw[0]) : cr * pw[0] - ci * pw[1]; }
-        }
-        *(u32x4*)(W + ((size_t)g * 512 + n) * 768 + kq * 8) = (u32x4){pk2(v[0], v[1]), pk2(v[2], v[3]), pk2(v[4], v[5]), pk2(v[6], v[7])};
+        const float pr[8] = {pa[0], pa[2], pb[0], pb[2], pc[0], pc[2], pd[0], pd[2]}, pi[8] = {pa[1], pa[3], pb[1], pb[3], pc[1], pc[3], pd[1], pd[3]};
+#pragma unroll
+        for (int j = 0; j < 8; ++j) { const float cr = j < 4 ? cr0[j & 3] : cr1[j & 3], ci = j < 4 ? ci0[j & 3] : ci1[j & 3];
+            v[j] = ri ? -(cr * pi[j] + ci * pr[j]) : cr * pr[j] - ci * pi[j]; }
+        *(u32x4*)(W + ((size_t)g * 512 + n) * 768 + 512 + kb * 8) = (u32x4){pk2(v[0], v[1]), pk2(v[2], v[3]), pk2(v[4], v[5]), pk2(v[6], v[7])};
     }
 }
 DI void s5_carry_phase(const Params& p) {
@@ -854,7 +1038,10 @@
     const float qsc = 0.07216878364870323f * LOG2E;
     const float qg0 = p.in[27][lane], qg1 = p.in[27][64 + lane], qg2 = p.in[27][128 + lane];
     const float kg0 = p.in[28][lane], kg1 = p.in[28][64 + lane], kg2 = p.in[28][128 + lane];
-    for (int r = blockIdx.x * NWV + wid; r < NR; r += gridDim.x * NWV) {
+    const int nbusy = (int)gridDim.x < 192 ? (int)gridDim.x : 192, nslots = nbusy + 3 * ((int)gridDim.x - nbusy);
+    const int myslots = (int)blockIdx.x < nbusy ? 1 : 3, slot0 = (int)blockIdx.x < nbusy ? (int)blockIdx.x : nbusy + 3 * ((int)blockIdx.x - nbusy);
+    for (int sj = 0; sj < myslots; ++sj)
+    for (int r = (slot0 + sj) * NWV + wid; r < NR; r += nslots * NWV) {
         const bool lat = r >= NCTX; const int b = row_batch(r), tp = row_tpos(r); const int t = tp - CTX;
         const bf16_t* q = QR + (size_t)r * 768; const bf16_t* kn = KN + (size_t)r * 512;
         float x[4][3], k[4][3];
@@ -912,23 +1099,23 @@
     s5_kk_phase(lds, p);
     GRID_SYNC();
     { EpiWin0 e{(bf16_t*)(ws + H_UA), (bf16_t*)(ws + S_CQN), (bf16_t*)(ws + S_CKVN), (float*)(ws + S_SSP), (float*)(ws + H_KR)};
-      gemm_phase(lds, A0, 1024, WB + W_IN0, 1024, 0, NR / 256, 5, e); }
+      pg8::EpiHead<EpiWin0> pe{e}; pg8::gemm_phase((LAS unsigned char*)lds, pg8::Gemm{A0, WB + W_IN0, 1024, 1024}, pg8::Order{0, NR / 256, 5, (int)nb, (int)bid}, pe); }
     s5_w1a_phase(p);
     { int rk, nrk; slack_rank((NR / 256) * 5, rk, nrk); transpose_range(lds, ws, p, p.jobs[4].tile0, p.jobs[7].tile0, rk, nrk); }
     GRID_SYNC();
     s5_w1b_phase(p);
     { EpiS1a e{(float*)(ws + H_E)};
-      gemm_phase(lds, (const bf16_t*)(ws + H_UA), 768, (const bf16_t*)(ws + H_W1A), 512, 0, 3, 1, e, 32, (size_t)CHR * 768, (size_t)256 * 512); }
+      (void)e; pg8::EpiS1a pe{(float*)(ws + H_E)}; pg8::gemm_phase((LAS unsigned char*)lds, pg8::Gemm{(const bf16_t*)(ws + H_UA), (const bf16_t*)(ws + H_W1A), 768, 512, (size_t)CHR * 768, (size_t)256 * 512}, pg8::Order{0, 3, 1, (int)nb, (int)bid, 32}, pe); }
     { int rk, nrk; slack_rank(96, rk, nrk); transpose_range(lds, ws, p, p.jobs[7].tile0, p.jobs[9].tile0, rk, nrk); }
     GRID_SYNC();
     s5_carry_phase(p);
     { EpiBf16 e{(bf16_t*)(ws + S_QRAW), 768, (const float*)(ws + S_SSP)};
       gemm_phase(lds, (const bf16_t*)(ws + S_CQN), 384, WB + W_QB, 384, 0, NR / 256, 3, e); }
     { EpiKV e{(bf16_t*)(ws + S_KNOPE), (bf16_t*)(ws + S_VT), (const float*)(ws + S_SSP)};
-      gemm_phase(lds, (const bf16_t*)(ws + S_CKVN), 256, WB + W_KVB, 256, 0, NR / 256, 4, e); }
+      gemm_phase(lds, (const bf16_t*)(ws + S_CKVN), 256, WB + W_KVB, 256, 0, NR / 256, 4, e, 1, 0, 0, 1, nb > 64 ? (int)nb - 16 : 0); }
     GRID_SYNC();
     { EpiS1b e{(bf16_t*)(ws + S_YG)};
-      gemm_phase(lds, (const bf16_t*)(ws + H_UA), 768, (const bf16_t*)(ws + A_W1B), 768, 0, 3, 2, e, 32, (size_t)CHR * 768, (size_t)512 * 768); }
+      (void)e; pg8::EpiS1b pe{(bf16_t*)(ws + S_YG)}; pg8::gemm_phase((LAS unsigned char*)lds, pg8::Gemm{(const bf16_t*)(ws + H_UA), (const bf16_t*)(ws + A_W1B), 768, 768, (size_t)CHR * 768, (size_t)512 * 768}, pg8::Order{0, 3, 2, (int)nb, (int)bid, 32}, pe); }
     mla_prep_phase(p);
     GRID_SYNC();
     { const bf16_t* QR = (const bf16_t*)(ws + S_QRAW); const bf16_t* KA = (const bf16_t*)(ws + S_KA); const bf16_t* VT = (const bf16_t*)(ws + S_VT);
@@ -949,23 +1136,23 @@
       gemm_phase(lds, (const bf16_t*)(ws + S_YG), 512, WB + W_GLU, 512, 0, NR / 256, 2, e); }
     GRID_SYNC();
     { EpiRes e{p.in[2], p.in[0], H, H + (size_t)NCTX * 1024, MOD + 0 * 3 * 6144 + 2048, 0};
-      gemm_phase(lds, A0, 1024, WB + W_OUT0, 1024, 2, NLAT / 256, 4, e);
+      (void)e; { pg8::EpiRes pe{p.in[0], H + (size_t)NCTX * 1024, MOD + 0 * 3 * 6144 + 2048}; pg8::gemm_phase((LAS unsigned char*)lds, pg8::Gemm{A0, WB + W_OUT0, 1024, 1024}, pg8::Order{2, NLAT / 256, 4, (int)nb, (int)bid}, pe); }
       thin_gemm_ctx<4>(lds, A0, 1024, WB + W_OUT0, 1024, p.in[2], H, MOD + 0 * 3 * 6144 + 2048); }
     GRID_SYNC();
     modulate_rows(p, 0, 1, false, 0);
     GRID_SYNC();
     { EpiSwiGLU e{(bf16_t*)(ws + S_HID)};
-      gemm_phase(lds, A0, 1024, WB + W_GU0, 1024, 0, NR / 256, 22, e); }
+      (void)e; pg8::EpiSwiGLU pe{(bf16_t*)(ws + S_HID)}; pg8::gemm_phase((LAS unsigned char*)lds, pg8::Gemm{A0, WB + W_GU0, 1024, 1024}, pg8::Order{0, NR / 256, 22, (int)nb, (int)bid}, pe); }
     { int rk, nrk; slack_rank((NR / 256) * 22, rk, nrk); transpose_range(lds, ws, p, p.jobs[9].tile0, p.jobs[9].tile0 + 704, rk, nrk); }
     GRID_SYNC();
     { EpiRes e{H, H + (size_t)NCTX * 1024, H, H + (size_t)NCTX * 1024, MOD + 0 * 3 * 6144 + 5120, 0};
-      gemm_phase(lds, (const bf16_t*)(ws + S_HID), FH, WB + W_D0, FH, 2, NLAT / 256, 4, e);
+      (void)e; { pg8::EpiRes pe{H + (size_t)NCTX * 1024, H + (size_t)NCTX * 1024, MOD + 0 * 3 * 6144 + 5120}; pg8::gemm_phase((LAS unsigned char*)lds, pg8::Gemm{(const bf16_t*)(ws + S_HID), WB + W_D0, FH, FH}, pg8::Order{2, NLAT / 256, 4, (int)nb, (int)bid}, pe); }
       thin_gemm_ctx<11>(lds, (const bf16_t*)(ws + S_HID), FH, WB + W_D0, FH, H, H, MOD + 0 * 3 * 6144 + 5120); }
     GRID_SYNC();
     modulate_rows(p, 1, 0, false, 0);
     GRID_SYNC();
     { EpiWin1 e{(bf16_t*)(ws + S1_Q), (bf16_t*)(ws + S1_K), (bf16_t*)(ws + S1_VT), p.in[31], p.in[32], (const float*)(ws + T_ROPE)};
-      gemm_phase(lds, A0, 1024, WB + W_IN1, 1024, 0, NR / 256, 6, e); }
+      pg8::EpiHead<EpiWin1> pe{e}; pg8::gemm_phase((LAS unsigned char*)lds, pg8::Gemm{A0, WB + W_IN1, 1024, 1024}, pg8::Order{0, NR / 256, 6, (int)nb, (int)bid}, pe); }
     { int rk, nrk; slack_rank((NR / 256) * 6, rk, nrk); transpose_range(lds, ws, p, p.jobs[9].tile0 + 704, p.njobtiles, rk, nrk); }
     GRID_SYNC();
     { const bf16_t* Q = (const bf16_t*)(ws + S1_Q); const bf16_t* K1 = (const bf16_t*)(ws + S1_K); const bf16_t* VT = (const bf16_t*)(ws + S1_VT);
@@ -980,15 +1167,15 @@
           win_attn_item<WNH>(lds, Q + row * 1024 + hq0 * 64, K1 + (size_t)(b * 4 + kvh) * TK * 64, VT + (size_t)(b * 4 + kvh) * 64 * TK, 4 + l0, 4 + l1, mref, p.in[33] + hq0, A0 + row * 1024 + hq0 * 64, i * 256); } }
     GRID_SYNC();
     { EpiRes e{H, H + (size_t)NCTX * 1024, nullptr, H + (size_t)NCTX * 1024, MOD + 1 * 3 * 6144 + 2048, 0};
-      gemm_phase(lds, A0, 1024, WB + W_OUT1, 1024, 2, NLAT / 256, 4, e); }
+      (void)e; pg8::EpiRes pe{H + (size_t)NCTX * 1024, H + (size_t)NCTX * 1024, MOD + 1 * 3 * 6144 + 2048}; pg8::gemm_phase((LAS unsigned char*)lds, pg8::Gemm{A0, WB + W_OUT1, 1024, 1024}, pg8::Order{2, NLAT / 256, 4, (int)nb, (int)bid}, pe); }
     GRID_SYNC();
     modulate_rows(p, 1, 1, false, NCTX);
     GRID_SYNC();
     { EpiSwiGLU e{(bf16_t*)(ws + S_HID)};
-      gemm_phase(lds, A0, 1024, WB + W_GU1, 1024, 2, NLAT / 256, 22, e); }
+      (void)e; pg8::EpiSwiGLU pe{(bf16_t*)(ws + S_HID)}; pg8::gemm_phase((LAS unsigned char*)lds, pg8::Gemm{A0, WB + W_GU1, 1024, 1024}, pg8::Order{2, NLAT / 256, 22, (int)nb, (int)bid}, pe); }
     GRID_SYNC();
     { EpiRes e{H, H + (size_t)NCTX * 1024, nullptr, p.out, MOD + 1 * 3 * 6144 + 5120, 0};
-      gemm_phase(lds, (const bf16_t*)(ws + S_HID), FH, WB + W_D1, FH, 2, NLAT / 256, 4, e); }
+      (void)e; pg8::EpiRes pe{H + (size_t)NCTX * 1024, p.out, MOD + 1 * 3 * 6144 + 5120}; pg8::gemm_phase((LAS unsigned char*)lds, pg8::Gemm{(const bf16_t*)(ws + S_HID), WB + W_D1, FH, FH}, pg8::Order{2, NLAT / 256, 4, (int)nb, (int)bid}, pe); }
 }
 
 extern "C" void kernel_launch(void* const* d_in, const int* in_sizes, int n_in, void* d_out, int out_size, void* d_ws, size_t ws_size, hipStream_t stream) {
@@ -1014,7 +1201,7 @@
     int t0 = 0;
     auto mk = [&](int idx, const float* a, const float* b, size_t dst, int K, int ld, int npad, int mode) {
         Job& j = p.jobs[idx]; j.a = a; j.b = b; j.ks = nullptr; j.dst = dst; j.K = K; j.ld = ld; j.ntk = K / 64; j.ntn = npad / 64; j.tile0 = t0; j.mode = mode; t0 += j.ntk * j.ntn; };
-    mk(0, p.in[11], nullptr, W_IN0, 1024, 1216, 1280, 0);
+    mk(0, p.in[11], nullptr, W_IN0, 1024, 1216, 1280, 2);
     mk(1, p.in[24], nullptr, W_QB, 384, 768, 768, 0);
     mk(2, p.in[26], nullptr, W_KVB, 256, 1024, 1024, 0);
     p.jobs[1].ks = p.in[23]; p.jobs[2].ks = p.in[25];
@@ -1022,7 +1209,7 @@
     mk(4, p.in[12], nullptr, W_OUT0, 1024, 1024, 1024, 0);
     mk(5, fg, fu, W_GU0, 1024, FH, 5632, 1);
     mk(6, fd, nullptr, W_D0, FH, 1024, 1024, 0);
-    mk(7, p.in[29], nullptr, W_IN1, 1024, 1536, 1536, 0);
+    mk(7, p.in[29], nullptr, W_IN1, 1024, 1536, 1536, 2);
     mk(8, p.in[30], nullptr, W_OUT1, 1024, 1024, 1024, 0);
     mk(9, fg + FW, fu + FW, W_GU1, 1024, FH, 5632, 1);
     mk(10, fd + FW, nullptr, W_D1, FH, 1024, 1024, 0);
```

After: 1.542 ms. -14.1%, faster.
